# Kernel optimization log

Measured on AMD Instinct MI355X. Metric: run time of the kernel, lower is better.

The kernel has to match this reference:

```python
import math
import jax, jax.numpy as jnp
from jax import lax

D_MODEL = 1024
BATCH = 4
SEQ = 4096
DEPTH = 1

MEM_LEN = 256
D_FF = 2752
MLA_HEADS = 4
MLA_Q_RANK = 384
MLA_KV_RANK = 256
MLA_NOPE = 128
MLA_ROPE = 64
MLA_V = 128
MLA_QK = MLA_NOPE + MLA_ROPE
MLA_WIDTH = MLA_HEADS * MLA_V
SSM_WIDTH = D_MODEL - MLA_WIDTH
SSM_GROUP = 16
SSM_GROUPS = SSM_WIDTH // SSM_GROUP
SSM_STATE = 64
DT_MIN = 1e-3
DT_MAX = 1e-1
XATTN_HEADS = 4
XATTN_HEAD_DIM = 128
XATTN_WIDTH = XATTN_HEADS * XATTN_HEAD_DIM
IN_SPLITS = [MLA_Q_RANK, MLA_Q_RANK + MLA_KV_RANK, MLA_Q_RANK + MLA_KV_RANK + MLA_ROPE]
IN_WIDTH = MLA_Q_RANK + MLA_KV_RANK + MLA_ROPE + SSM_WIDTH
Q_BLOCK = 128
ROPE_THETA = 10000.0
EPS = 1e-6


def rms_norm(x, g):
    xf = x.astype(jnp.float32)
    y = xf * lax.rsqrt(jnp.mean(xf * xf, axis=-1, keepdims=True) + EPS)
    return (y * g.astype(jnp.float32)).astype(x.dtype)


def swiglu(h, w_gate, w_up, w_down):
    return (jax.nn.silu(h @ w_gate) * (h @ w_up)) @ w_down


def rope(x, pos):
    half = x.shape[-1] // 2
    inv = ROPE_THETA ** (-jnp.arange(half, dtype=jnp.float32) / half)
    ang = (pos.astype(jnp.float32)[..., None] * inv)[:, :, None, :]
    cos, sin = jnp.cos(ang), jnp.sin(ang)
    x1 = x[..., :half].astype(jnp.float32)
    x2 = x[..., half:].astype(jnp.float32)
    return jnp.concatenate([x1 * cos - x2 * sin, x2 * cos + x1 * sin], axis=-1).astype(x.dtype)


def causal_block_attention(q, k, v):
    B, S, H, Dk = q.shape
    Dv = v.shape[-1]
    nb = S // Q_BLOCK
    scale = Dk ** -0.5
    qb = q.reshape(B, nb, Q_BLOCK, H, Dk).transpose(1, 0, 2, 3, 4)
    kpos = jnp.arange(S)

    def one_block(args):
        q_blk, i = args
        s = jnp.einsum('bqhd,bkhd->bhqk', q_blk, k).astype(jnp.float32) * scale
        qpos = i * Q_BLOCK + jnp.arange(Q_BLOCK)
        s = jnp.where(qpos[:, None] >= kpos[None, :], s, -jnp.inf)
        p = jax.nn.softmax(s, axis=-1).astype(v.dtype)
        return jnp.einsum('bhqk,bkhd->bqhd', p, v)

    out = lax.map(one_block, (qb, jnp.arange(nb)))
    return out.transpose(1, 0, 2, 3, 4).reshape(B, S, H, Dv)


def mla_mixer(c_q_in, c_kv_in, k_r, pos, q_norm, w_uq, kv_norm, w_ukv, qk_norm_q, qk_norm_k):
    B, S, _ = c_q_in.shape
    c_q = rms_norm(c_q_in, q_norm)
    q = (c_q @ w_uq).reshape(B, S, MLA_HEADS, MLA_QK)
    c_kv = rms_norm(c_kv_in, kv_norm)
    kv = (c_kv @ w_ukv).reshape(B, S, MLA_HEADS, MLA_NOPE + MLA_V)
    k_nope, v = kv[..., :MLA_NOPE], kv[..., MLA_NOPE:]
    k_rope = jnp.broadcast_to(k_r[:, :, None, :], (B, S, MLA_HEADS, MLA_ROPE))
    k = jnp.concatenate([k_nope, k_rope], axis=-1)
    q = rms_norm(q, qk_norm_q)
    k = rms_norm(k, qk_norm_k)
    q = jnp.concatenate([q[..., :MLA_NOPE], rope(q[..., MLA_NOPE:], pos)], axis=-1)
    k = jnp.concatenate([k[..., :MLA_NOPE], rope(k[..., MLA_NOPE:], pos)], axis=-1)
    o = causal_block_attention(q, k, v)
    return o.reshape(B, S, MLA_WIDTH)


def _complex_linear_combine(e1, e2):
    a1r, a1i, b1r, b1i = e1
    a2r, a2i, b2r, b2i = e2
    ar = a2r * a1r - a2i * a1i
    ai = a2r * a1i + a2i * a1r
    br = a2r * b1r - a2i * b1i + b2r
    bi = a2r * b1i + a2i * b1r + b2i
    return (ar, ai, br, bi)


def s5_mixer(u, a_re, a_im, log_dt, b_re, b_im, c_re, c_im, d, w_glu, b_glu):
    B, S, _ = u.shape
    f32 = jnp.float32
    uf = u.astype(f32).reshape(B, S, SSM_GROUPS, SSM_GROUP)
    lr, li = a_re.astype(f32), a_im.astype(f32)
    dt = jnp.exp(log_dt.astype(f32))[:, None]
    decay = jnp.exp(lr * dt)
    ar = decay * jnp.cos(li * dt)
    ai = decay * jnp.sin(li * dt)
    den = lr * lr + li * li
    nr = ar - 1.0
    coef_r = (nr * lr + ai * li) / den
    coef_i = (ai * lr - nr * li) / den
    br, bi = b_re.astype(f32), b_im.astype(f32)
    bbar_r = coef_r[..., None] * br - coef_i[..., None] * bi
    bbar_i = coef_r[..., None] * bi + coef_i[..., None] * br
    bu_r = jnp.einsum('bsgh,gph->bsgp', uf, bbar_r)
    bu_i = jnp.einsum('bsgh,gph->bsgp', uf, bbar_i)
    ar_t = jnp.broadcast_to(ar, bu_r.shape)
    ai_t = jnp.broadcast_to(ai, bu_r.shape)
    _, _, xr, xi = lax.associative_scan(_complex_linear_combine, (ar_t, ai_t, bu_r, bu_i), axis=1)
    y = (jnp.einsum('bsgp,ghp->bsgh', xr, c_re.astype(f32))
         - jnp.einsum('bsgp,ghp->bsgh', xi, c_im.astype(f32))
         + d.astype(f32) * uf)
    y = y.reshape(B, S, SSM_WIDTH)
    g = jax.nn.gelu(y)
    out = g * jax.nn.sigmoid(g @ w_glu.astype(f32) + b_glu.astype(f32))
    return out.astype(u.dtype)


def memory_cross_attention(h, mem, mem_norm, w_q, w_kv, qn, kn, w_o):
    B, S, _ = h.shape
    M = mem.shape[1]
    q = (h @ w_q).reshape(B, S, XATTN_HEADS, XATTN_HEAD_DIM)
    m = rms_norm(mem, mem_norm)
    kv = (m @ w_kv).reshape(B, M, 2, XATTN_HEADS, XATTN_HEAD_DIM)
    k, v = kv[:, :, 0], kv[:, :, 1]
    q = rms_norm(q, qn)
    k = rms_norm(k, kn)
    s = jnp.einsum('bshd,bmhd->bhsm', q, k).astype(jnp.float32) * (XATTN_HEAD_DIM ** -0.5)
    p = jax.nn.softmax(s, axis=-1).astype(v.dtype)
    o = jnp.einsum('bhsm,bmhd->bshd', p, v).reshape(B, S, XATTN_WIDTH)
    return o @ w_o


def setup_inputs(seed: int = 0) -> dict:
    key = jax.random.key(seed)
    ks = iter(jax.random.split(key, 48))
    f32 = jnp.float32

    def nrm(shape):
        return jax.random.normal(next(ks), (DEPTH,) + shape, f32)

    def w(shape, fan_in):
        return nrm(shape) * (fan_in ** -0.5)

    def gain(dim):
        return 1.0 + 0.02 * nrm((dim,))

    x = jax.random.normal(next(ks), (BATCH, SEQ, D_MODEL), f32)
    mem = jax.random.normal(next(ks), (BATCH, MEM_LEN, D_MODEL), f32)
    positions = (jax.random.randint(next(ks), (BATCH, 1), 0, 1024, jnp.int32)
                 + jnp.arange(SEQ, dtype=jnp.int32)[None, :])
    ffn1_norm = gain(D_MODEL)
    ffn1_w_gate = w((D_MODEL, D_FF), D_MODEL)
    ffn1_w_up = w((D_MODEL, D_FF), D_MODEL)
    ffn1_w_down = w((D_FF, D_MODEL), D_FF)
    mix_norm = gain(D_MODEL)
    w_in = w((D_MODEL, IN_WIDTH), D_MODEL)
    mla_q_norm = gain(MLA_Q_RANK)
    mla_w_uq = w((MLA_Q_RANK, MLA_HEADS * MLA_QK), MLA_Q_RANK)
    mla_kv_norm = gain(MLA_KV_RANK)
    mla_w_ukv = w((MLA_KV_RANK, MLA_HEADS * (MLA_NOPE + MLA_V)), MLA_KV_RANK)
    mla_qk_norm_q = gain(MLA_QK)
    mla_qk_norm_k = gain(MLA_QK)
    n = jnp.arange(SSM_STATE, dtype=f32)
    ssm_a_re = -0.5 + 0.01 * nrm((SSM_GROUPS, SSM_STATE))
    ssm_a_im = math.pi * n + 0.01 * nrm((SSM_GROUPS, SSM_STATE))
    ssm_log_dt = jax.random.uniform(next(ks), (DEPTH, SSM_GROUPS), f32, math.log(DT_MIN), math.log(DT_MAX))
    ssm_b_re = nrm((SSM_GROUPS, SSM_STATE, SSM_GROUP)) * (0.5 / SSM_GROUP) ** 0.5
    ssm_b_im = nrm((SSM_GROUPS, SSM_STATE, SSM_GROUP)) * (0.5 / SSM_GROUP) ** 0.5
    ssm_c_re = nrm((SSM_GROUPS, SSM_GROUP, SSM_STATE)) * (0.5 / SSM_STATE) ** 0.5
    ssm_c_im = nrm((SSM_GROUPS, SSM_GROUP, SSM_STATE)) * (0.5 / SSM_STATE) ** 0.5
    ssm_d = nrm((SSM_GROUPS, SSM_GROUP))
    ssm_w_glu = w((SSM_WIDTH, SSM_WIDTH), SSM_WIDTH)
    ssm_b_glu = 0.01 * nrm((SSM_WIDTH,))
    out_norm_mla = gain(MLA_WIDTH)
    out_norm_ssm = gain(SSM_WIDTH)
    w_o = w((MLA_WIDTH + SSM_WIDTH, D_MODEL), MLA_WIDTH + SSM_WIDTH)
    xattn_norm = gain(D_MODEL)
    mem_norm = gain(D_MODEL)
    xattn_w_q = w((D_MODEL, XATTN_WIDTH), D_MODEL)
    xattn_w_kv = w((D_MODEL, 2 * XATTN_WIDTH), D_MODEL)
    xattn_q_norm = gain(XATTN_HEAD_DIM)
    xattn_k_norm = gain(XATTN_HEAD_DIM)
    xattn_w_o = w((XATTN_WIDTH, D_MODEL), XATTN_WIDTH)
    ffn2_norm = gain(D_MODEL)
    ffn2_w_gate = w((D_MODEL, D_FF), D_MODEL)
    ffn2_w_up = w((D_MODEL, D_FF), D_MODEL)
    ffn2_w_down = w((D_FF, D_MODEL), D_FF)
    return {
        'x': x, 'mem': mem, 'positions': positions,
        'ffn1_norm': ffn1_norm, 'ffn1_w_gate': ffn1_w_gate, 'ffn1_w_up': ffn1_w_up, 'ffn1_w_down': ffn1_w_down,
        'mix_norm': mix_norm, 'w_in': w_in,
        'mla_q_norm': mla_q_norm, 'mla_w_uq': mla_w_uq, 'mla_kv_norm': mla_kv_norm, 'mla_w_ukv': mla_w_ukv,
        'mla_qk_norm_q': mla_qk_norm_q, 'mla_qk_norm_k': mla_qk_norm_k,
        'ssm_a_re': ssm_a_re, 'ssm_a_im': ssm_a_im, 'ssm_log_dt': ssm_log_dt,
        'ssm_b_re': ssm_b_re, 'ssm_b_im': ssm_b_im, 'ssm_c_re': ssm_c_re, 'ssm_c_im': ssm_c_im,
        'ssm_d': ssm_d, 'ssm_w_glu': ssm_w_glu, 'ssm_b_glu': ssm_b_glu,
        'out_norm_mla': out_norm_mla, 'out_norm_ssm': out_norm_ssm, 'w_o': w_o,
        'xattn_norm': xattn_norm, 'mem_norm': mem_norm, 'xattn_w_q': xattn_w_q, 'xattn_w_kv': xattn_w_kv,
        'xattn_q_norm': xattn_q_norm, 'xattn_k_norm': xattn_k_norm, 'xattn_w_o': xattn_w_o,
        'ffn2_norm': ffn2_norm, 'ffn2_w_gate': ffn2_w_gate, 'ffn2_w_up': ffn2_w_up, 'ffn2_w_down': ffn2_w_down,
    }


def reference(x, mem, positions,
              ffn1_norm, ffn1_w_gate, ffn1_w_up, ffn1_w_down,
              mix_norm, w_in,
              mla_q_norm, mla_w_uq, mla_kv_norm, mla_w_ukv, mla_qk_norm_q, mla_qk_norm_k,
              ssm_a_re, ssm_a_im, ssm_log_dt, ssm_b_re, ssm_b_im, ssm_c_re, ssm_c_im,
              ssm_d, ssm_w_glu, ssm_b_glu,
              out_norm_mla, out_norm_ssm, w_o,
              xattn_norm, mem_norm, xattn_w_q, xattn_w_kv, xattn_q_norm, xattn_k_norm, xattn_w_o,
              ffn2_norm, ffn2_w_gate, ffn2_w_up, ffn2_w_down):
    for l in range(DEPTH):
        x = x + 0.5 * swiglu(rms_norm(x, ffn1_norm[l]), ffn1_w_gate[l], ffn1_w_up[l], ffn1_w_down[l])
        h = rms_norm(x, mix_norm[l])
        proj = h @ w_in[l]
        c_q_in, c_kv_in, k_r, u = jnp.split(proj, IN_SPLITS, axis=-1)
        y_mla = mla_mixer(c_q_in, c_kv_in, k_r, positions, mla_q_norm[l], mla_w_uq[l],
                          mla_kv_norm[l], mla_w_ukv[l], mla_qk_norm_q[l], mla_qk_norm_k[l])
        y_ssm = s5_mixer(u, ssm_a_re[l], ssm_a_im[l], ssm_log_dt[l], ssm_b_re[l], ssm_b_im[l],
                         ssm_c_re[l], ssm_c_im[l], ssm_d[l], ssm_w_glu[l], ssm_b_glu[l])
        y = jnp.concatenate([rms_norm(y_mla, out_norm_mla[l]), rms_norm(y_ssm, out_norm_ssm[l])], axis=-1)
        x = x + y @ w_o[l]
        x = x + memory_cross_attention(rms_norm(x, xattn_norm[l]), mem, mem_norm[l], xattn_w_q[l],
                                       xattn_w_kv[l], xattn_q_norm[l], xattn_k_norm[l], xattn_w_o[l])
        x = x + 0.5 * swiglu(rms_norm(x, ffn2_norm[l]), ffn2_w_gate[l], ffn2_w_up[l], ffn2_w_down[l])
    return x
```

## Files before the change

kernel.hip:

```cpp
#include <hip/hip_runtime.h>
#include <cstdint>
#include <cstdio>

typedef unsigned short bf16_t;
typedef short bf16x8 __attribute__((ext_vector_type(8)));
typedef short bf16x4 __attribute__((ext_vector_type(4)));
typedef float f32x4 __attribute__((ext_vector_type(4)));
typedef float f32x16 __attribute__((ext_vector_type(16)));
typedef unsigned u32x2 __attribute__((ext_vector_type(2)));
typedef unsigned u32x4 __attribute__((ext_vector_type(4)));

constexpr int BATCH = 4, SEQ = 4096, DM = 1024, T = BATCH * SEQ, MEML = 256, TM = BATCH * MEML;
constexpr int DFF = 2752, DFFP = 2816, NUP = 2 * DFFP;
constexpr int NIN = 1280;
constexpr int PQ = 0, PKR = 384, PKV = 512, PU = 768;
constexpr int QRANK = 384, KVRANK = 256, NH = 4, DQK = 192, DNOPE = 128, DROPE = 64, DV = 128;
constexpr int SSMW = 512, SG = 32, SP = 64;
constexpr float EPS = 1e-6f;
constexpr float LOG2E = 1.4426950408889634f;
constexpr float QSCALE = 0.07216878364870322f * LOG2E;
constexpr float XSCALE = 0.08838834764831845f * LOG2E;

constexpr size_t MiB = 1u << 20;
constexpr size_t WS_CTL = 0;
constexpr size_t WS_W1T = 1 * MiB;
constexpr size_t WS_WD1T = 12 * MiB;
constexpr size_t WS_W2T = 18 * MiB;
constexpr size_t WS_WD2T = 29 * MiB;
constexpr size_t WS_WINT = 35 * MiB;
constexpr size_t WS_WUQT = 38 * MiB;
constexpr size_t WS_WUKVT = 39 * MiB;
constexpr size_t WS_WGLUT = 40 * MiB;
constexpr size_t WS_WOT = 41 * MiB;
constexpr size_t WS_WXQT = 43 * MiB;
constexpr size_t WS_WXKVT = 44 * MiB;
constexpr size_t WS_WXOT = 46 * MiB;
constexpr size_t WS_ROPE = 63 * MiB;
constexpr size_t WS_SS = 67 * MiB;
constexpr size_t WS_SSQ = WS_SS + 256 * 1024;
constexpr size_t WS_SSKR = WS_SSQ + 128 * 1024;
constexpr size_t WS_SSKV = WS_SSKR + 64 * 1024;
constexpr size_t WS_SSY = 68 * MiB;
constexpr size_t WS_SSMEM = WS_SSY + 512 * 1024;
constexpr size_t WS_MEMB = 69 * MiB;
constexpr size_t WS_XK = 71 * MiB;
constexpr size_t WS_XVT = 72 * MiB;
constexpr size_t WS_XV = 73 * MiB;
constexpr size_t WS_XB = 74 * MiB;
constexpr size_t WS_G = 106 * MiB;
constexpr size_t WS_H = 106 * MiB;
constexpr size_t WS_CQ = WS_H;
constexpr size_t WS_CKV = WS_H + 12 * MiB;
constexpr size_t WS_U = WS_H + 20 * MiB;
constexpr size_t WS_KR = WS_H + 36 * MiB;
constexpr size_t WS_Q = WS_H + 40 * MiB;
constexpr size_t WS_K = WS_H + 64 * MiB;
constexpr size_t WS_XQ = WS_Q;
constexpr size_t WS_XO = WS_K;
constexpr size_t WS_KT = 194 * MiB;
constexpr size_t WS_BST = 195 * MiB;
constexpr size_t WS_CMT = 199 * MiB;
constexpr size_t WS_VT = 203 * MiB;
constexpr size_t WS_V = 47 * MiB;
constexpr size_t WS_YCAT = 210 * MiB;
constexpr size_t WS_END = 256 * MiB;

__device__ __forceinline__ unsigned f2bf(float f) { unsigned u = __builtin_bit_cast(unsigned, f); return (u + 0x7fffu + ((u >> 16) & 1u)) >> 16; }
typedef float f32x2_t __attribute__((ext_vector_type(2))); typedef __bf16 bf16x2_t __attribute__((ext_vector_type(2)));
__device__ __forceinline__ unsigned pk2(float lo, float hi) { f32x2_t v = {lo, hi}; bf16x2_t b = __builtin_convertvector(v, bf16x2_t); return __builtin_bit_cast(unsigned, b); }
__device__ __forceinline__ float bf2f(unsigned short b) { return __builtin_bit_cast(float, (unsigned)b << 16); }
__device__ __forceinline__ float wave_sum(float v) {
#pragma unroll
    for (int o = 1; o < 64; o <<= 1) v += __shfl_xor(v, o);
    return v;
}
__device__ __forceinline__ float quad_row_sum(float v) { v += __shfl_xor(v, 16); v += __shfl_xor(v, 32); return v; }
__device__ __forceinline__ void st_bf4(bf16_t* p, f32x4 v) { u32x2 w; w.x = pk2(v[0], v[1]); w.y = pk2(v[2], v[3]); *(u32x2*)p = w; }
__device__ __forceinline__ float dot4(f32x4 v) { return (v[0] * v[0] + v[1] * v[1]) + (v[2] * v[2] + v[3] * v[3]); }

#define LAS __attribute__((address_space(3)))
#define GAS __attribute__((address_space(1)))
struct Params { const void* in[39]; float* out; unsigned char* ws; };
__device__ __forceinline__ const void* karg(int i) {
    unsigned long long p;
    asm volatile("s_load_dwordx2 %0, %1, %2\n\ts_waitcnt lgkmcnt(0)" : "=s"(p) : "s"(__builtin_amdgcn_kernarg_segment_ptr()), "i"(8 * i) : "memory");
    return (const void*)(const GAS void*)p;
}

struct WDesc { const float* W; const float* W2; int ldw; int Ksrc; bf16_t* dst; int N; int K; const float* g; const float* g2; int gsplit; int mode; int ncols_src; int pad; };
__device__ __forceinline__ int src_chunk_col(const WDesc& d, int c, const float*& src) {
    src = d.W;
    switch (d.mode) {
        case 0: return (32 * c < d.ncols_src) ? 32 * c : -1;
        case 1: { const int pn = c >> 3, q = c & 7; const int col = 128 * pn + 32 * (q & 3); if (q >= 4) src = d.W2; return col < d.ncols_src ? col : -1; }
        case 2: { if (c < 12) return 32 * c; if (c < 14) return 640 + 32 * (c - 12); if (c < 16) return -1; if (c < 24) return 384 + 32 * (c - 16); return 704 + 32 * (c - 24); }
        case 3: { const int h = c >> 3, q = c & 7; if (q < 3) return 192 * h + 32 * q; if (q == 3) return 192 * h + 128; if (q == 4) return 192 * h + 96; if (q == 7) return 192 * h + 160; return -1; }
    }
    return -1;
}
constexpr int NWMAT = 12;
__device__ __forceinline__ WDesc get_wdesc(unsigned char* ws, int m) {
#define FI(i) ((const float*)karg(i))
#define WB(off) ((bf16_t*)(ws + (off)))
    switch (m) {
        case 0: return WDesc{FI(4), FI(5), DFF, DM, WB(WS_W1T), NUP, DM, FI(3), FI(3), DM, 1, DFF, 0};
        case 1: return WDesc{FI(36), FI(37), DFF, DM, WB(WS_W2T), NUP, DM, FI(35), FI(35), DM, 1, DFF, 0};
        case 2: return WDesc{FI(6), nullptr, DM, DFF, WB(WS_WD1T), DM, DFFP, nullptr, nullptr, 0, 0, DM, 0};
        case 3: return WDesc{FI(38), nullptr, DM, DFF, WB(WS_WD2T), DM, DFFP, nullptr, nullptr, 0, 0, DM, 0};
        case 4: return WDesc{FI(8), nullptr, 1216, DM, WB(WS_WINT), NIN, DM, FI(7), FI(7), DM, 2, 1216, 0};
        case 5: return WDesc{FI(10), nullptr, 768, QRANK, WB(WS_WUQT), 1024, QRANK, FI(9), FI(9), QRANK, 3, 768, 0};
        case 6: return WDesc{FI(12), nullptr, 1024, KVRANK, WB(WS_WUKVT), 1024, KVRANK, FI(11), FI(11), KVRANK, 0, 1024, 0};
        case 7: return WDesc{FI(23), nullptr, 512, 512, WB(WS_WGLUT), 512, 512, nullptr, nullptr, 0, 0, 512, 0};
        case 8: return WDesc{FI(27), nullptr, DM, DM, WB(WS_WOT), DM, DM, FI(25), FI(26), 512, 0, DM, 0};
        case 9: return WDesc{FI(30), nullptr, 512, DM, WB(WS_WXQT), 512, DM, FI(28), FI(28), DM, 0, 512, 0};
        case 10: return WDesc{FI(31), nullptr, DM, DM, WB(WS_WXKVT), DM, DM, FI(29), FI(29), DM, 0, DM, 0};
        default: return WDesc{FI(34), nullptr, DM, 512, WB(WS_WXOT), DM, 512, nullptr, nullptr, 0, 0, DM, 0};
    }
#undef FI
#undef WB
}
__device__ __forceinline__ int wmat_tiles(int m) {
    switch (m) { case 0: case 1: return (NUP / 64) * (DM / 64); case 2: case 3: return (DM / 64) * (DFFP / 64); case 4: return (NIN / 64) * (DM / 64); case 5: return 16 * (QRANK / 64);
        case 6: return 16 * (KVRANK / 64); case 7: return 64; case 8: return 256; case 9: return 8 * 16; case 10: return 256; default: return 16 * 8; }
}
constexpr int WTILES_TOTAL = 2 * (NUP / 64) * (DM / 64) + 2 * (DM / 64) * (DFFP / 64) + (NIN / 64) * (DM / 64) + 16 * (QRANK / 64) + 16 * (KVRANK / 64) + 64 + 256 + 128 + 256 + 128;
__device__ __forceinline__ void convert_tile_load(const WDesc& d, int nc, int kc, int vtid, float* tile, int& valid) {
    const float* src0; const float* src1; const int c0 = src_chunk_col(d, 2 * nc, src0), c1 = src_chunk_col(d, 2 * nc + 1, src1); const int k0 = 64 * kc;
    valid = (k0 < d.Ksrc) ? ((c0 >= 0 ? 1 : 0) | (c1 >= 0 ? 2 : 0)) : 0;
    if (valid) {
        for (int e = vtid; e < 64 * 64; e += 256) { const int kk = e >> 6, nn = e & 63; const int k = k0 + kk; const int sub = nn >> 5; const int cc = sub ? c1 : c0; const float* src = sub ? src1 : src0;
            float gg = 1.f; if (d.g) gg = (k < d.gsplit) ? d.g[k] : d.g2[k - d.gsplit];
            tile[kk * 65 + nn] = (cc >= 0) ? src[(size_t)k * d.ldw + cc + (nn & 31)] * gg : 0.f; }
    }
}
__device__ __forceinline__ void convert_tile_store(const WDesc& d, int nc, int kc, int vtid, const float* tile, int valid) {
    const int k0 = 64 * kc;
    for (int e = vtid; e < 64 * 8; e += 256) { const int nn = e >> 3, ch = e & 7;
        u32x4 o = {0u, 0u, 0u, 0u};
        if (valid) { o.x = pk2(tile[(8 * ch + 0) * 65 + nn], tile[(8 * ch + 1) * 65 + nn]); o.y = pk2(tile[(8 * ch + 2) * 65 + nn], tile[(8 * ch + 3) * 65 + nn]);
                     o.z = pk2(tile[(8 * ch + 4) * 65 + nn], tile[(8 * ch + 5) * 65 + nn]); o.w = pk2(tile[(8 * ch + 6) * 65 + nn], tile[(8 * ch + 7) * 65 + nn]); }
        *(u32x4*)(d.dst + (size_t)(64 * nc + nn) * d.K + k0 + 8 * ch) = o; }
}
__device__ __forceinline__ void convert_item_wave(const WDesc& d, int nc, int kc, int lane, LAS float* scr) {
    const float* src; const int col0 = src_chunk_col(d, nc, src); const int k0 = 64 * kc, n0 = 32 * nc; const int c = lane & 7;
    if (col0 < 0 || k0 >= d.Ksrc) {
#pragma unroll
        for (int j = 0; j < 4; ++j) { const int n = (lane >> 3) + 8 * j; *(u32x4*)(d.dst + (size_t)(n0 + n) * d.K + k0 + 8 * c) = (u32x4){0u, 0u, 0u, 0u}; }
        return; }
    const float* sp = src + (size_t)(k0 + (lane >> 3)) * d.ldw + col0 + 4 * c;
    f32x4 v[8]; float gg[8];
#pragma unroll
    for (int i = 0; i < 8; ++i) { v[i] = *(const f32x4*)(sp + (size_t)(8 * i) * d.ldw); const int k = k0 + (lane >> 3) + 8 * i; gg[i] = d.g ? ((k < d.gsplit) ? d.g[k] : d.g2[k - d.gsplit]) : 1.f; }
#pragma unroll
    for (int i = 0; i < 8; ++i) { LAS float* w = scr + ((lane >> 3) + 8 * i) * 33 + 4 * c; w[0] = v[i][0] * gg[i]; w[1] = v[i][1] * gg[i]; w[2] = v[i][2] * gg[i]; w[3] = v[i][3] * gg[i]; }
    asm volatile("s_waitcnt lgkmcnt(0)" ::: "memory");
#pragma unroll
    for (int j = 0; j < 4; ++j) { const int n = (lane >> 3) + 8 * j; const LAS float* s = scr + (8 * c) * 33 + n;
        u32x4 o; o.x = pk2(s[0 * 33], s[1 * 33]); o.y = pk2(s[2 * 33], s[3 * 33]); o.z = pk2(s[4 * 33], s[5 * 33]); o.w = pk2(s[6 * 33], s[7 * 33]);
        *(u32x4*)(d.dst + (size_t)(n0 + n) * d.K + k0 + 8 * c) = o; }
    asm volatile("s_waitcnt lgkmcnt(0)" ::: "memory");
}
__device__ __forceinline__ void convert_subset(unsigned mask, int wrank, int nwaves, int lane, LAS float* scr, unsigned char* ws) {
    for (int m = 0; m < NWMAT; ++m) { if (!((mask >> m) & 1u)) continue;
        const WDesc d = get_wdesc(ws, m); const int nt = 2 * wmat_tiles(m), nch = d.N / 32;
        for (int r = wrank; r < nt; r += nwaves) convert_item_wave(d, r % nch, r / nch, lane, scr); }
}
constexpr unsigned WM_P0 = (1u << 0) | (1u << 2) | (1u << 4) | (1u << 5) | (1u << 6) | (1u << 7) | (1u << 10);
constexpr unsigned WM_P6 = (1u << 1) | (1u << 8) | (1u << 9);
constexpr unsigned WM_P8 = (1u << 3) | (1u << 11);
constexpr int NCONV_ITEMS = 2 * WTILES_TOTAL, NROW_ITEMS = T / 8, NMEM_ITEMS = TM / 8, NROPE_ITEMS = T * 32 / 512, NP0_ITEMS = NROW_ITEMS + NMEM_ITEMS + NROPE_ITEMS;
constexpr int CW_Q0 = 64;
__device__ __forceinline__ void row_to_bf16(const float* x, bf16_t* out, float* ss4, int row, int lane) {
    const f32x4* xr = (const f32x4*)(x + (size_t)row * DM) + lane; float s = 0.f;
    unsigned long long* o8 = (unsigned long long*)(out + (size_t)row * DM) + lane;
#pragma unroll
    for (int j = 0; j < 4; ++j) { const f32x4 v = xr[64 * j]; s += dot4(v); o8[64 * j] = (unsigned long long)pk2(v[0], v[1]) | ((unsigned long long)pk2(v[2], v[3]) << 32); }
    s = wave_sum(s);
    if (lane < 4) ss4[row * 4 + lane] = lane == 0 ? s : 0.f;
}
__device__ __forceinline__ void rope_entry(const int* pos, float2* tab, int idx) {
    const int t = idx >> 5, i = idx & 31;
    const double inv = exp2(-(double)i / 32.0 * 13.287712379549449);
    double a = (double)pos[t] * inv; a -= 6.283185307179586 * rint(a / 6.283185307179586);
    float s, c; sincosf((float)a, &s, &c); tab[idx] = make_float2(c, s);
}

__device__ __forceinline__ float rs_from4(const float* ss4, int row, float invc) { const f32x4 s = *(const f32x4*)(ss4 + 4 * row); return rsqrtf(((s[0] + s[1]) + (s[2] + s[3])) * invc + EPS); }

namespace pg8 {
#define PG8_LAS __attribute__((address_space(3)))
constexpr int BM = 256, BK = 64, HALF = 128, HTB = HALF * BK * 2, STAGE_BYTES = 8 * HTB, NXCD = 8, WGM = 8;
__host__ __device__ __forceinline__ int lds_byte(int r, int c) { const int st = (r >> 4) * 2 + (c >> 5), rr = r & 15, cc = c & 31, ob = rr * 64 + cc * 2; return st * 1024 + (ob ^ (((ob >> 9) & 1) << 5)); }
__host__ __device__ __forceinline__ void stage_rc(int b, int& R, int& C) { const int st = b / 1024, sb = b % 1024, swz = sb ^ (((sb >> 9) & 1) << 5); R = (st >> 1) * 16 + swz / 64; C = (st & 1) * 32 + (swz % 64) / 2; }
__host__ __device__ __forceinline__ int perm32(int rho) { const int n = rho >> 4, i = rho & 15; return 8 * (i >> 2) + 4 * n + (i & 3); }
struct Unit { int pm, pn; };
struct Gemm { const bf16_t* A; const bf16_t* Bt; int lda; int K; int M, N; };
struct StaticOrder {
    int nM, nN, nwg, G, c;
    __device__ void init(int M, int N, int G_, int c_) { nM = M / BM; nN = N / BM; nwg = nM * nN; G = G_; c = c_; }
    __device__ bool next(int i, Unit& u) const {
        const long L = (long)i * G + c; if (c < 0 || L >= nwg) return false;
        int wgid = (int)L; { const int q = nwg / NXCD, r = nwg % NXCD, xcd = wgid % NXCD, off = wgid / NXCD; wgid = (xcd < r ? xcd * (q + 1) : r * (q + 1) + (xcd - r) * q) + off; }
        const int nig = WGM * nN, gid = wgid / nig, fm = gid * WGM, gsz = (nM - fm) < WGM ? (nM - fm) : WGM;
        u.pm = fm + ((wgid % nig) % gsz); u.pn = (wgid % nig) / gsz; return true;
    }
};
template <class Epi>
__device__ __forceinline__ void gemm_phase(int tid, PG8_LAS unsigned char* lds, PG8_LAS float* scr, const Gemm g, const StaticOrder& S, const Epi& E) {
    const int wid = __builtin_amdgcn_readfirstlane(tid >> 6), lane = tid & 63, wr = wid >> 2, wc = wid & 3, fr = lane & 15, fq = lane >> 4;
    const int K = g.K, nt = K / BK;
    unsigned voffA[2], voffB[2];
#pragma unroll
    for (int i = 0; i < 2; ++i) { int R, C; stage_rc(tid * 16 + i * 8192, R, C); const int Rb = Epi::PERM ? ((R & ~31) + perm32(R & 31)) : R;
        voffA[i] = (unsigned)(R * g.lda + C) * 2u; voffB[i] = (unsigned)(Rb * K + C) * 2u; }
    const size_t kstep = (size_t)(BK * 2);
    const size_t hstepA = (size_t)HALF * g.lda * 2, hstepB = (size_t)HALF * K * 2;
    const size_t tstepA = 2 * hstepA, tstepB = 2 * hstepB;
    const unsigned ldsw = (unsigned)wid * 1024u;
    const int aoff = lds_byte(wr * 64 + fr, fq * 8), boff = lds_byte(wc * 32 + fr, fq * 8);
#define PG8_SA(b, h) (((b) * 2 + (h)) * HTB)
#define PG8_SB(b, h) ((4 + (b) * 2 + (h)) * HTB)
#define PG8_STAGE(bufoff, gbase, voff) do { _Pragma("unroll") for (int _i = 0; _i < 2; ++_i) \
        __builtin_amdgcn_global_load_lds((const unsigned*)((const char*)(gbase) + (voff)[_i]), (PG8_LAS unsigned*)(lds + (bufoff) + ldsw + _i * 8192), 16, 0, 0); } while (0)
#define PG8_LDA(dst, b, h) do { _Pragma("unroll") for (int m = 0; m < 4; ++m) _Pragma("unroll") for (int k = 0; k < 2; ++k) dst[m][k] = *(const PG8_LAS bf16x8*)(lds + PG8_SA(b, h) + aoff + m * 2048 + k * 1024); } while (0)
#define PG8_LDB(dst, b, h) do { _Pragma("unroll") for (int n = 0; n < 2; ++n) _Pragma("unroll") for (int k = 0; k < 2; ++k) dst[n][k] = *(const PG8_LAS bf16x8*)(lds + PG8_SB(b, h) + boff + n * 2048 + k * 1024); } while (0)
#define PG8_MMA(ai, bj, At, Bt) do { __builtin_amdgcn_s_setprio(1); _Pragma("unroll") for (int m = 0; m < 4; ++m) _Pragma("unroll") for (int n = 0; n < 2; ++n) _Pragma("unroll") for (int k = 0; k < 2; ++k) \
        acc[ai][bj][m][n] = __builtin_amdgcn_mfma_f32_16x16x32_bf16(Bt[n][k], At[m][k], acc[ai][bj][m][n], 0, 0, 0); __builtin_amdgcn_s_setprio(0); } while (0)
#define PG8_WAIT_V(n) asm volatile("s_waitcnt vmcnt(" #n ")" ::: "memory")
#define PG8_WAIT_L(n) asm volatile("s_waitcnt lgkmcnt(" #n ")" ::: "memory")
#define PG8_BAR __builtin_amdgcn_s_barrier()
#define PG8_SCHED __builtin_amdgcn_sched_barrier(0)
    Unit cur, nxt; int ui = 0;
    if (!S.next(0, cur)) return;
    f32x4 acc[2][2][4][2];
#pragma unroll
    for (int a = 0; a < 2; ++a)
#pragma unroll
        for (int b = 0; b < 2; ++b)
#pragma unroll
            for (int m = 0; m < 4; ++m)
#pragma unroll
                for (int n = 0; n < 2; ++n) acc[a][b][m][n] = (f32x4){0.f, 0.f, 0.f, 0.f};
    bf16x8 At[4][2], B0[2][2], B1[2][2];
    const char* cA = (const char*)g.A + (size_t)cur.pm * tstepA; const char* cB = (const char*)g.Bt + (size_t)cur.pn * tstepB;
    PG8_STAGE(PG8_SB(0, 0), cB, voffB); PG8_STAGE(PG8_SB(0, 1), cB + hstepB, voffB); PG8_STAGE(PG8_SA(0, 0), cA, voffA); PG8_STAGE(PG8_SA(0, 1), cA + hstepA, voffA);
    if (wr == 1) PG8_BAR;
    PG8_WAIT_V(2); PG8_BAR;
    PG8_STAGE(PG8_SB(1, 0), cB + kstep, voffB); PG8_STAGE(PG8_SA(1, 0), cA + kstep, voffA); PG8_STAGE(PG8_SB(1, 1), cB + hstepB + kstep, voffB);
    PG8_WAIT_V(6); PG8_BAR;
    for (;;) {
        const bool has_next = S.next(ui + 1, nxt);
        const char* nA = has_next ? (const char*)g.A + (size_t)nxt.pm * tstepA : cA; const char* nB = has_next ? (const char*)g.Bt + (size_t)nxt.pn * tstepB : cB;
#pragma unroll 1
        for (int t = 0; t < nt; t += 2) {
            const bool last = (t == nt - 2);
            const char* a1 = cA + (size_t)(t + 1) * kstep;
            const char* a2 = last ? nA : cA + (size_t)(t + 2) * kstep; const char* b2 = last ? nB : cB + (size_t)(t + 2) * kstep;
            const char* a3 = a2 + kstep; const char* b3 = b2 + kstep;
            if constexpr (Epi::HAS_MID) { if (t == E.tmid) { int t2 = tid; asm volatile("" : "+v"(t2)); E.mid(acc, cur, wr, t2 & 15); } }
            PG8_LDB(B0, 0, 0); PG8_LDB(B1, 0, 1); PG8_SCHED; PG8_LDA(At, 0, 0); PG8_STAGE(PG8_SA(1, 1), a1 + hstepA, voffA);
            PG8_WAIT_V(8); PG8_WAIT_L(0); PG8_BAR; PG8_MMA(0, 0, At, B0); PG8_MMA(0, 1, At, B1); PG8_BAR; PG8_SCHED;
            PG8_LDA(At, 0, 1); PG8_STAGE(PG8_SB(0, 0), b2, voffB); PG8_STAGE(PG8_SB(0, 1), b2 + hstepB, voffB); PG8_STAGE(PG8_SA(0, 0), a2, voffA);
            PG8_WAIT_V(8); PG8_WAIT_L(0); PG8_BAR; PG8_MMA(1, 0, At, B0); PG8_MMA(1, 1, At, B1); PG8_BAR; PG8_SCHED;
            PG8_LDB(B0, 1, 0); PG8_LDB(B1, 1, 1); PG8_SCHED; PG8_LDA(At, 1, 0); PG8_STAGE(PG8_SA(0, 1), a2 + hstepA, voffA);
            PG8_WAIT_V(8); PG8_WAIT_L(0); PG8_BAR; PG8_MMA(0, 0, At, B0); PG8_MMA(0, 1, At, B1); PG8_BAR; PG8_SCHED;
            PG8_LDA(At, 1, 1); PG8_STAGE(PG8_SB(1, 0), b3, voffB); PG8_STAGE(PG8_SB(1, 1), b3 + hstepB, voffB); PG8_STAGE(PG8_SA(1, 0), a3, voffA);
            PG8_WAIT_V(8); PG8_WAIT_L(0); PG8_BAR; PG8_MMA(1, 0, At, B0); PG8_MMA(1, 1, At, B1); PG8_BAR; PG8_SCHED;
        }
        if (wr == 0) PG8_BAR;
        { int t2 = tid; asm volatile("" : "+v"(t2)); const int efr = t2 & 15, efq = (t2 >> 4) & 3;
          E(acc, cur, wr, wc, efr, efq, scr); }
        if (!has_next) break;
#pragma unroll
        for (int a = 0; a < 2; ++a)
#pragma unroll
            for (int b = 0; b < 2; ++b)
#pragma unroll
                for (int m = 0; m < 4; ++m)
#pragma unroll
                    for (int n = 0; n < 2; ++n) acc[a][b][m][n] = (f32x4){0.f, 0.f, 0.f, 0.f};
        cur = nxt; cA = nA; cB = nB; ++ui;
        if (wr == 1) PG8_BAR;
    }
    PG8_WAIT_V(0);
    PG8_BAR;
#undef PG8_SA
#undef PG8_SB
#undef PG8_STAGE
#undef PG8_LDA
#undef PG8_LDB
#undef PG8_MMA
#undef PG8_WAIT_V
#undef PG8_WAIT_L
#undef PG8_BAR
#undef PG8_SCHED
}
}

typedef f32x4 Acc[2][2][4][2];
#define PROW(ai, m) (u.pm * 256 + (ai) * 128 + wr * 64 + (m) * 16 + fr)
#define EPI_FOR_AM _Pragma("unroll") for (int ai = 0; ai < 2; ++ai) _Pragma("unroll") for (int m = 0; m < 4; ++m)
#define EPI_FENCE asm volatile("" ::: "memory")
__device__ __forceinline__ u32x4 pack8(f32x4 a, f32x4 b) { u32x4 w; w.x = pk2(a[0], a[1]); w.y = pk2(a[2], a[3]); w.z = pk2(b[0], b[1]); w.w = pk2(b[2], b[3]); return w; }
template <int NV> __device__ __forceinline__ void xch_rows(float (&v)[2][4][NV], LAS float* scr, int wr, int wc, int fr, int fq) {
    EPI_FOR_AM {
#pragma unroll
        for (int k = 0; k < NV; ++k) { const float t = quad_row_sum(v[ai][m][k]); if (fq == 0) scr[((ai * 128 + wr * 64 + m * 16 + fr) * 4 + wc) * NV + k] = t; } }
    asm volatile("s_waitcnt lgkmcnt(0)" ::: "memory"); __builtin_amdgcn_s_barrier(); asm volatile("" ::: "memory");
    EPI_FOR_AM { const LAS float* p = scr + (ai * 128 + wr * 64 + m * 16 + fr) * 4 * NV;
#pragma unroll
        for (int k = 0; k < NV; ++k) v[ai][m][k] = (p[k] + p[NV + k]) + (p[2 * NV + k] + p[3 * NV + k]); }
}
__device__ __forceinline__ float silu_mul(float g, float u) { return g / (1.f + __expf(-g)) * u; }

#define EB16(off) ((bf16_t*)(ws + (off)))
#define EF32(off) ((float*)(ws + (off)))
#define EFI(i) ((const float*)karg(i))
template <int FFN> struct PEpiUp {
    static constexpr bool PERM = true, HAS_MID = false; int tmid; unsigned char* ws;
    __device__ __forceinline__ void operator()(Acc& acc, const pg8::Unit& u, int wr, int wc, int fr, int fq, LAS float*) const {
        const float* ss = EF32(WS_SS); bf16_t* H = EB16(WS_H);
        EPI_FOR_AM { const int r = PROW(ai, m); const float rs = rs_from4(ss, r, 1.f / DM); f32x4 h0, h1;
#pragma unroll
            for (int i = 0; i < 4; ++i) { h0[i] = silu_mul(acc[ai][0][m][0][i] * rs, acc[ai][1][m][0][i] * rs); h1[i] = silu_mul(acc[ai][0][m][1][i] * rs, acc[ai][1][m][1][i] * rs); }
            *(u32x4*)(H + (size_t)r * DFFP + 128 * u.pn + 32 * wc + 8 * fq) = pack8(h0, h1); }
    }
};
__device__ __forceinline__ void unpack8(u32x4 w, f32x4& a, f32x4& b) { a[0] = __builtin_bit_cast(float, w.x << 16); a[1] = __builtin_bit_cast(float, w.x & 0xffff0000u); a[2] = __builtin_bit_cast(float, w.y << 16); a[3] = __builtin_bit_cast(float, w.y & 0xffff0000u);
    b[0] = __builtin_bit_cast(float, w.z << 16); b[1] = __builtin_bit_cast(float, w.z & 0xffff0000u); b[2] = __builtin_bit_cast(float, w.w << 16); b[3] = __builtin_bit_cast(float, w.w & 0xffff0000u); }
template <int MODE> struct PEpiRes {
    static constexpr bool PERM = true, HAS_MID = false; int tmid; unsigned char* ws;
    __device__ __forceinline__ void operator()(Acc& acc, const pg8::Unit& u, int wr, int wc, int fr, int fq, LAS float* scr) const {
        bf16_t* xb = EB16(WS_XB); float* ssout = EF32(WS_SS); const float alpha = (MODE == 1) ? 1.f : 0.5f;
        float part[2][4][1];
        EPI_FOR_AM { const int r = PROW(ai, m); float s = 0.f;
#pragma unroll
            for (int bj = 0; bj < 2; ++bj) { const size_t off = (size_t)r * DM + 256 * u.pn + 128 * bj + 32 * wc + 8 * fq; f32x4 r0, r1;
                if (MODE == 0) { const float* x = EFI(0); r0 = *(const f32x4*)(x + off); r1 = *(const f32x4*)(x + off + 4); } else unpack8(*(const u32x4*)(xb + off), r0, r1);
                const f32x4 v0 = r0 + acc[ai][bj][m][0] * alpha, v1 = r1 + acc[ai][bj][m][1] * alpha;
                if (MODE == 2) { float* out = (float*)karg(39); *(f32x4*)(out + off) = v0; *(f32x4*)(out + off + 4) = v1; }
                else { *(u32x4*)(xb + off) = pack8(v0, v1); s += dot4(v0) + dot4(v1); } }
            part[ai][m][0] = s; EPI_FENCE; }
        if (MODE != 2) { xch_rows<1>(part, scr, wr, wc, fr, fq); if (wc == 0 && fq == 0) EPI_FOR_AM ssout[PROW(ai, m) * 4 + u.pn] = part[ai][m][0]; }
    }
};
struct PEpiWo {
    static constexpr bool PERM = true, HAS_MID = true; int tmid; unsigned char* ws;
    __device__ __forceinline__ void rsv(int row, float& rm, float& rsm) const { const float* ssy = EF32(WS_SSY); const f32x4 a = *(const f32x4*)(ssy + 8 * row), b = *(const f32x4*)(ssy + 8 * row + 4);
        rm = rsqrtf(((a[0] + a[1]) + (a[2] + a[3])) * (1.f / 512) + EPS); rsm = rsqrtf((b[0] + b[1]) * (1.f / 512) + EPS); }
    __device__ __forceinline__ void mid(Acc& acc, const pg8::Unit& u, int wr, int fr) const {
        EPI_FOR_AM { float rm, rsm; rsv(PROW(ai, m), rm, rsm); const float q = rm / rsm;
#pragma unroll
            for (int bj = 0; bj < 2; ++bj)
#pragma unroll
                for (int n = 0; n < 2; ++n) acc[ai][bj][m][n] = acc[ai][bj][m][n] * q; }
    }
    __device__ __forceinline__ void operator()(Acc& acc, const pg8::Unit& u, int wr, int wc, int fr, int fq, LAS float* scr) const {
        bf16_t* xb = EB16(WS_XB); float* ssout = EF32(WS_SS);
        float part[2][4][1];
        EPI_FOR_AM { const int r = PROW(ai, m); float rm, rsm; rsv(r, rm, rsm); float s = 0.f;
#pragma unroll
            for (int bj = 0; bj < 2; ++bj) { const size_t off = (size_t)r * DM + 256 * u.pn + 128 * bj + 32 * wc + 8 * fq; f32x4 r0, r1; unpack8(*(const u32x4*)(xb + off), r0, r1);
                const f32x4 v0 = r0 + acc[ai][bj][m][0] * rsm, v1 = r1 + acc[ai][bj][m][1] * rsm; *(u32x4*)(xb + off) = pack8(v0, v1); s += dot4(v0) + dot4(v1); }
            part[ai][m][0] = s; EPI_FENCE; }
        xch_rows<1>(part, scr, wr, wc, fr, fq); if (wc == 0 && fq == 0) EPI_FOR_AM ssout[PROW(ai, m) * 4 + u.pn] = part[ai][m][0];
    }
};
struct PEpiIn {
    static constexpr bool PERM = true, HAS_MID = false; int tmid; unsigned char* ws;
    __device__ __forceinline__ void operator()(Acc& acc, const pg8::Unit& u, int wr, int wc, int fr, int fq, LAS float* scr) const {
        const float* ss = EF32(WS_SS); float* ssq = EF32(WS_SSQ); float* sskr = EF32(WS_SSKR); float* sskv = EF32(WS_SSKV);
        float part[2][4][2];
        EPI_FOR_AM { const int r = PROW(ai, m); const float rs = rs_from4(ss, r, 1.f / DM);
#pragma unroll
            for (int bj = 0; bj < 2; ++bj) { const f32x4 v0 = acc[ai][bj][m][0] * rs, v1 = acc[ai][bj][m][1] * rs; const int c = 128 * bj + 32 * wc + 8 * fq; bf16_t* dst = nullptr;
                if (u.pn == 0) dst = EB16(WS_CQ) + (size_t)r * QRANK + c;
                else if (u.pn == 1) { if (bj == 0) dst = EB16(WS_CQ) + (size_t)r * QRANK + 256 + c; else if (wc < 2) dst = EB16(WS_KR) + (size_t)r * 64 + (c - 128); }
                else if (u.pn == 2) dst = EB16(WS_CKV) + (size_t)r * KVRANK + c;
                else dst = EB16(WS_U) + (size_t)r * SSMW + 256 * (u.pn - 3) + c;
                if (dst) *(u32x4*)dst = pack8(v0, v1);
                part[ai][m][bj] = dot4(v0) + dot4(v1); } }
        if (u.pn < 3) {
            if (u.pn == 1 && wc >= 2) EPI_FOR_AM part[ai][m][1] = 0.f;
            xch_rows<2>(part, scr, wr, wc, fr, fq);
            if (wc == 0 && fq == 0) EPI_FOR_AM { const int r = PROW(ai, m);
                if (u.pn == 0) ssq[2 * r] = part[ai][m][0] + part[ai][m][1];
                else if (u.pn == 1) { ssq[2 * r + 1] = part[ai][m][0]; sskr[r] = part[ai][m][1]; }
                else sskv[r] = part[ai][m][0] + part[ai][m][1]; } }
    }
};
struct PEpiQ {
    static constexpr bool PERM = true, HAS_MID = false; int tmid; unsigned char* ws;
    __device__ __forceinline__ void operator()(Acc& acc, const pg8::Unit& u, int wr, int wc, int fr, int fq, LAS float* scr) const {
        const float* ssq = EF32(WS_SSQ); bf16_t* Q = EB16(WS_Q); const float2* tab = (const float2*)(ws + WS_ROPE);
        float part[2][4][1];
        EPI_FOR_AM { const int r = PROW(ai, m); const float rs = rsqrtf((ssq[2 * r] + ssq[2 * r + 1]) * (1.f / QRANK) + EPS); float s = 0.f;
#pragma unroll
            for (int bj = 0; bj < 2; ++bj)
#pragma unroll
                for (int n = 0; n < 2; ++n) { acc[ai][bj][m][n] = acc[ai][bj][m][n] * rs; s += dot4(acc[ai][bj][m][n]); }
            part[ai][m][0] = s; }
        xch_rows<1>(part, scr, wr, wc, fr, fq);
        const float* gq = EFI(13);
        EPI_FOR_AM { const int r = PROW(ai, m); const float rh = rsqrtf(part[ai][m][0] * (1.f / DQK) + EPS) * QSCALE;
            bf16_t* qp = Q + (size_t)r * (NH * DQK) + DQK * u.pn;
            if (wc < 3) { const f32x4 g0 = *(const f32x4*)(gq + 32 * wc + 8 * fq), g1 = *(const f32x4*)(gq + 32 * wc + 8 * fq + 4);
                *(u32x4*)(qp + 32 * wc + 8 * fq) = pack8(acc[ai][0][m][0] * g0 * rh, acc[ai][0][m][1] * g1 * rh);
                if (wc == 0) { const f32x4 h0 = *(const f32x4*)(gq + 96 + 8 * fq), h1 = *(const f32x4*)(gq + 96 + 8 * fq + 4);
                    *(u32x4*)(qp + 96 + 8 * fq) = pack8(acc[ai][1][m][0] * h0 * rh, acc[ai][1][m][1] * h1 * rh); }
            } else { f32x4 o1[2], o2[2];
#pragma unroll
                for (int n = 0; n < 2; ++n) { const f32x4 g1 = *(const f32x4*)(gq + 128 + 8 * fq + 4 * n), g2 = *(const f32x4*)(gq + 160 + 8 * fq + 4 * n);
#pragma unroll
                    for (int i = 0; i < 4; ++i) { const float2 cs = tab[(size_t)r * 32 + 8 * fq + 4 * n + i]; const float x1 = acc[ai][0][m][n][i] * g1[i] * rh, x2 = acc[ai][1][m][n][i] * g2[i] * rh;
                        o1[n][i] = x1 * cs.x - x2 * cs.y; o2[n][i] = x2 * cs.x + x1 * cs.y; } }
                *(u32x4*)(qp + 128 + 8 * fq) = pack8(o1[0], o1[1]); *(u32x4*)(qp + 160 + 8 * fq) = pack8(o2[0], o2[1]); } EPI_FENCE; }
    }
};
template <bool WITH_VT> struct PEpiKV {
    static constexpr bool PERM = true, HAS_MID = false; int tmid; unsigned char* ws;
    __device__ __forceinline__ void operator()(Acc& acc, const pg8::Unit& u, int wr, int wc, int fr, int fq, LAS float* scr) const {
        const float* sskv = EF32(WS_SSKV); const float* sskr = EF32(WS_SSKR); const float2* tab = (const float2*)(ws + WS_ROPE); const bf16_t* krb = EB16(WS_KR); bf16_t* K = EB16(WS_K); bf16_t* V = EB16(WS_V); bf16_t* Vt = EB16(WS_VT);
        float part[2][4][1];
        EPI_FOR_AM { const int r = PROW(ai, m); const float rs = rsqrtf(sskv[r] * (1.f / KVRANK) + EPS);
#pragma unroll
            for (int bj = 0; bj < 2; ++bj)
#pragma unroll
                for (int n = 0; n < 2; ++n) acc[ai][bj][m][n] = acc[ai][bj][m][n] * rs;
            part[ai][m][0] = dot4(acc[ai][0][m][0]) + dot4(acc[ai][0][m][1]); }
        xch_rows<1>(part, scr, wr, wc, fr, fq);
        const float* gk = EFI(14);
        EPI_FOR_AM { const int r = PROW(ai, m); const float rk = rsqrtf((part[ai][m][0] + sskr[r]) * (1.f / DQK) + EPS);
            bf16_t* kp = K + (size_t)r * (NH * DQK) + DQK * u.pn;
            const f32x4 g0 = *(const f32x4*)(gk + 32 * wc + 8 * fq), g1 = *(const f32x4*)(gk + 32 * wc + 8 * fq + 4);
            *(u32x4*)(kp + 32 * wc + 8 * fq) = pack8(acc[ai][0][m][0] * g0 * rk, acc[ai][0][m][1] * g1 * rk);
            *(u32x4*)(V + (size_t)r * 512 + 128 * u.pn + 32 * wc + 8 * fq) = pack8(acc[ai][1][m][0], acc[ai][1][m][1]);
            if (WITH_VT) { const int b = r / SEQ, t = r % SEQ;
#pragma unroll
                for (int n = 0; n < 2; ++n)
#pragma unroll
                    for (int i = 0; i < 4; ++i) Vt[((size_t)(b * NH + u.pn) * DV + 32 * wc + 8 * fq + 4 * n + i) * SEQ + t] = (bf16_t)f2bf(acc[ai][1][m][n][i]); }
            const int idx = 8 * wc + 2 * fq; const bf16_t* kr = krb + (size_t)r * 64;
            const unsigned a1 = *(const unsigned*)(kr + idx), a2 = *(const unsigned*)(kr + 32 + idx); const f32x4 cs = *(const f32x4*)((const float*)tab + ((size_t)r * 32 + idx) * 2);
            const float x1a = bf2f((unsigned short)(a1 & 0xffff)) * gk[128 + idx] * rk, x1b = bf2f((unsigned short)(a1 >> 16)) * gk[129 + idx] * rk;
            const float x2a = bf2f((unsigned short)(a2 & 0xffff)) * gk[160 + idx] * rk, x2b = bf2f((unsigned short)(a2 >> 16)) * gk[161 + idx] * rk;
            *(unsigned*)(kp + 128 + idx) = pk2(x1a * cs[0] - x2a * cs[1], x1b * cs[2] - x2b * cs[3]);
            *(unsigned*)(kp + 160 + idx) = pk2(x2a * cs[0] + x1a * cs[1], x2b * cs[2] + x1b * cs[3]); EPI_FENCE; }
    }
};
struct PEpiGlu {
    static constexpr bool PERM = true, HAS_MID = false; int tmid; unsigned char* ws;
    __device__ __forceinline__ void operator()(Acc& acc, const pg8::Unit& u, int wr, int wc, int fr, int fq, LAS float* scr) const {
        const bf16_t* G = EB16(WS_G); const float* bias = EFI(24); bf16_t* ycat = EB16(WS_YCAT); float* ssy = EF32(WS_SSY);
        float part[2][4][1];
        EPI_FOR_AM { const int r = PROW(ai, m); float s = 0.f;
#pragma unroll
            for (int bj = 0; bj < 2; ++bj) { const int col = 256 * u.pn + 128 * bj + 32 * wc + 8 * fq; const bf16x8 gb = *(const bf16x8*)(G + (size_t)r * SSMW + col); f32x4 o[2];
#pragma unroll
                for (int n = 0; n < 2; ++n) { const f32x4 bv = *(const f32x4*)(bias + col + 4 * n);
#pragma unroll
                    for (int i = 0; i < 4; ++i) { const float g = bf2f((unsigned short)gb[4 * n + i]); o[n][i] = g / (1.f + __expf(-(acc[ai][bj][m][n][i] + bv[i]))); } s += dot4(o[n]); }
                *(u32x4*)(ycat + (size_t)r * DM + 512 + col) = pack8(o[0], o[1]); }
            part[ai][m][0] = s; }
        xch_rows<1>(part, scr, wr, wc, fr, fq); if (wc == 0 && fq == 0) EPI_FOR_AM ssy[PROW(ai, m) * 8 + 4 + u.pn] = part[ai][m][0];
    }
};
struct PEpiXQ {
    static constexpr bool PERM = true, HAS_MID = false; int tmid; unsigned char* ws;
    __device__ __forceinline__ void operator()(Acc& acc, const pg8::Unit& u, int wr, int wc, int fr, int fq, LAS float* scr) const {
        const float* ss = EF32(WS_SS); bf16_t* XQ = EB16(WS_XQ);
        float part[2][4][2];
        EPI_FOR_AM { const int r = PROW(ai, m); const float rs = rs_from4(ss, r, 1.f / DM);
#pragma unroll
            for (int bj = 0; bj < 2; ++bj) { acc[ai][bj][m][0] = acc[ai][bj][m][0] * rs; acc[ai][bj][m][1] = acc[ai][bj][m][1] * rs; part[ai][m][bj] = dot4(acc[ai][bj][m][0]) + dot4(acc[ai][bj][m][1]); } }
        xch_rows<2>(part, scr, wr, wc, fr, fq);
        const float* gq = EFI(32);
        const f32x4 g0 = *(const f32x4*)(gq + 32 * wc + 8 * fq), g1 = *(const f32x4*)(gq + 32 * wc + 8 * fq + 4);
        EPI_FOR_AM { const int r = PROW(ai, m);
#pragma unroll
            for (int bj = 0; bj < 2; ++bj) { const float rh = rsqrtf(part[ai][m][bj] * (1.f / 128) + EPS) * XSCALE;
                *(u32x4*)(XQ + (size_t)r * 512 + 256 * u.pn + 128 * bj + 32 * wc + 8 * fq) = pack8(acc[ai][bj][m][0] * g0 * rh, acc[ai][bj][m][1] * g1 * rh); } }
    }
};
template <bool WITH_VT> struct PEpiMemKV {
    static constexpr bool PERM = true, HAS_MID = false; int tmid; unsigned char* ws;
    __device__ __forceinline__ void operator()(Acc& acc, const pg8::Unit& u, int wr, int wc, int fr, int fq, LAS float* scr) const {
        const float* ss = EF32(WS_SSMEM); bf16_t* XK = EB16(WS_XK); bf16_t* XV = EB16(WS_XV); bf16_t* XVt = EB16(WS_XVT);
        float part[2][4][2];
        EPI_FOR_AM { const int r = PROW(ai, m); const float rs = rs_from4(ss, r, 1.f / DM);
#pragma unroll
            for (int bj = 0; bj < 2; ++bj) { acc[ai][bj][m][0] = acc[ai][bj][m][0] * rs; acc[ai][bj][m][1] = acc[ai][bj][m][1] * rs; part[ai][m][bj] = dot4(acc[ai][bj][m][0]) + dot4(acc[ai][bj][m][1]); } }
        if (u.pn < 2) {
            xch_rows<2>(part, scr, wr, wc, fr, fq);
            const float* gk = EFI(33);
            const f32x4 g0 = *(const f32x4*)(gk + 32 * wc + 8 * fq), g1 = *(const f32x4*)(gk + 32 * wc + 8 * fq + 4);
            EPI_FOR_AM { const int r = PROW(ai, m);
#pragma unroll
                for (int bj = 0; bj < 2; ++bj) { const float rh = rsqrtf(part[ai][m][bj] * (1.f / 128) + EPS);
                    *(u32x4*)(XK + (size_t)r * 512 + 256 * u.pn + 128 * bj + 32 * wc + 8 * fq) = pack8(acc[ai][bj][m][0] * g0 * rh, acc[ai][bj][m][1] * g1 * rh); } }
        } else {
            EPI_FOR_AM { const int r = PROW(ai, m), b = r / MEML, mm = r % MEML;
#pragma unroll
                for (int bj = 0; bj < 2; ++bj) { const int c0 = 256 * (u.pn - 2) + 128 * bj + 32 * wc + 8 * fq;
                    *(u32x4*)(XV + (size_t)r * 512 + c0) = pack8(acc[ai][bj][m][0], acc[ai][bj][m][1]);
                    if (WITH_VT) {
#pragma unroll
                        for (int n = 0; n < 2; ++n)
#pragma unroll
                            for (int i = 0; i < 4; ++i) { const int c = c0 + 4 * n + i, h = c >> 7, d = c & 127; XVt[((size_t)(b * NH + h) * 128 + d) * MEML + mm] = (bf16_t)f2bf(acc[ai][bj][m][n][i]); } } } }
        }
    }
};
template <int DK, int DVv, bool CAUSAL> __device__ __forceinline__ void attn_simple_vb(int qblk, int bh, int vtid, const bf16_t* Q, const bf16_t* K, const bf16_t* Vt, bf16_t* O, float* ssout, int ldq, int ldk, int ldo, int ssld, int Sq, int Skv) {
    const int lane = vtid & 63, w = vtid >> 6, c = lane & 31, hi = lane >> 5;
    const int b = bh / NH, h = bh % NH, q0 = 128 * qblk + 32 * w;
    const bf16_t* qp = Q + (size_t)(b * Sq + q0 + c) * ldq + h * DK + 8 * hi;
    f32x16 o[DVv / 32];
#pragma unroll
    for (int d = 0; d < DVv / 32; ++d)
#pragma unroll
        for (int r = 0; r < 16; ++r) o[d][r] = 0.f;
    float m = -1e30f, l = 0.f;
    const int ntile = CAUSAL ? (q0 / 32 + 1) : (Skv / 32);
    const bf16_t* kbase = K + (size_t)(b * Skv) * ldk + h * DK + 8 * hi;
    const bf16_t* vbase = Vt + (size_t)bh * DVv * Skv;
    for (int tt = 0; tt < ntile; ++tt) {
        const int key0 = 32 * tt;
        f32x16 p;
#pragma unroll
        for (int r = 0; r < 16; ++r) p[r] = 0.f;
        const bf16_t* kp = kbase + (size_t)(key0 + c) * ldk;
#pragma unroll
        for (int s = 0; s < DK / 16; ++s) { const bf16x8 kf = *(const bf16x8*)(kp + 16 * s); const bf16x8 qf = *(const bf16x8*)(qp + 16 * s); p = __builtin_amdgcn_mfma_f32_32x32x16_bf16(kf, qf, p, 0, 0, 0); }
        if (CAUSAL && tt == ntile - 1) {
#pragma unroll
            for (int r = 0; r < 16; ++r) { const int key = key0 + (r & 3) + 8 * (r >> 2) + 4 * hi; if (key > q0 + c) p[r] = -INFINITY; }
        }
        float tm = p[0];
#pragma unroll
        for (int r = 1; r < 16; ++r) tm = fmaxf(tm, p[r]);
        tm = fmaxf(tm, __shfl_xor(tm, 32));
        const float mn = fmaxf(m, tm), alpha = exp2f(m - mn); m = mn;
        float ps = 0.f;
#pragma unroll
        for (int r = 0; r < 16; ++r) { p[r] = exp2f(p[r] - mn); ps += p[r]; }
        l = l * alpha + ps;
        bf16x8 pf[2];
#pragma unroll
        for (int s = 0; s < 2; ++s)
#pragma unroll
            for (int j = 0; j < 8; ++j) pf[s][j] = (short)f2bf(p[8 * s + j]);
#pragma unroll
        for (int d = 0; d < DVv / 32; ++d) {
#pragma unroll
            for (int r = 0; r < 16; ++r) o[d][r] *= alpha;
            const bf16_t* vp = vbase + (size_t)(32 * d + c) * Skv + key0 + 4 * hi;
#pragma unroll
            for (int s = 0; s < 2; ++s) { const bf16x4 v0 = *(const bf16x4*)(vp + 16 * s), v1 = *(const bf16x4*)(vp + 16 * s + 8);
                const bf16x8 vf = {v0[0], v0[1], v0[2], v0[3], v1[0], v1[1], v1[2], v1[3]};
                o[d] = __builtin_amdgcn_mfma_f32_32x32x16_bf16(vf, pf[s], o[d], 0, 0, 0); }
        }
    }
    l += __shfl_xor(l, 32); const float il = 1.f / l; float ss = 0.f;
    bf16_t* op = O + (size_t)(b * Sq + q0 + c) * ldo + h * DVv;
#pragma unroll
    for (int d = 0; d < DVv / 32; ++d)
#pragma unroll
        for (int g = 0; g < 4; ++g) { f32x4 v = {o[d][4 * g] * il, o[d][4 * g + 1] * il, o[d][4 * g + 2] * il, o[d][4 * g + 3] * il}; ss += dot4(v); st_bf4(op + 32 * d + 8 * g + 4 * hi, v); }
    if (ssout) { ss += __shfl_xor(ss, 32); if (hi == 0) ssout[(size_t)(b * Sq + q0 + c) * ssld + h] = ss; }
}

__device__ __forceinline__ void ssm_seq_wave(int bg, int p, const bf16_t* proj, const float* a_re, const float* a_im, const float* log_dt, const float* b_re, const float* b_im, const float* c_re, const float* c_im, const float* dd, bf16_t* G) {
    const int b = bg / SG, g = bg % SG;
    const float lr = a_re[g * SP + p], li = a_im[g * SP + p], dt = expf(log_dt[g]);
    const float decay = expf(lr * dt); float sn, cs; sincosf(li * dt, &sn, &cs);
    const float ar = decay * cs, ai = decay * sn, den = lr * lr + li * li, nr = ar - 1.f;
    const float cr = (nr * lr + ai * li) / den, ci = (ai * lr - nr * li) / den;
    float bbr[16], bbi[16], ccr[16], cci[16];
#pragma unroll
    for (int h = 0; h < 16; ++h) { const float br = b_re[(g * SP + p) * 16 + h], bi = b_im[(g * SP + p) * 16 + h]; bbr[h] = cr * br - ci * bi; bbi[h] = cr * bi + ci * br;
        ccr[h] = c_re[(g * 16 + h) * SP + p]; cci[h] = c_im[(g * 16 + h) * SP + p]; }
    const float dmy = dd[g * 16 + (p & 15)];
    float xr = 0.f, xi = 0.f;
    for (int t = 0; t < SEQ; ++t) {
        const bf16_t* up = proj + (size_t)(b * SEQ + t) * SSMW + g * 16;
        const bf16x8 u0 = *(const bf16x8*)up, u1 = *(const bf16x8*)(up + 8);
        float u[16];
#pragma unroll
        for (int h = 0; h < 8; ++h) { u[h] = bf2f((unsigned short)u0[h]); u[8 + h] = bf2f((unsigned short)u1[h]); }
        float bur = 0.f, bui = 0.f;
#pragma unroll
        for (int h = 0; h < 16; ++h) { bur += bbr[h] * u[h]; bui += bbi[h] * u[h]; }
        const float nxr = ar * xr - ai * xi + bur, nxi = ar * xi + ai * xr + bui; xr = nxr; xi = nxi;
        float ymine = 0.f;
#pragma unroll
        for (int h = 0; h < 16; ++h) { float v = wave_sum(xr * ccr[h] - xi * cci[h]); if ((p & 15) == h) ymine = v + dmy * u[h]; }
        if (p < 16) { const float y = ymine; const float gl = 0.5f * y * (1.f + tanhf(0.7978845608028654f * (y + 0.044715f * y * y * y)));
            G[(size_t)(b * SEQ + t) * SSMW + g * 16 + p] = (bf16_t)f2bf(gl); }
    }
}
namespace att {
typedef short v4i16_t __attribute__((ext_vector_type(4)));
__device__ __forceinline__ unsigned voff_b(unsigned row, unsigned ch) { return 256u * row + 16u * (ch ^ (((row & 3u) << 2) | ((row >> 2) & 3u))); }
template <int DK> struct Cfg { static constexpr int KB = 64 * DK * 2, VB = 64 * 128 * 2, STG = KB + VB, NPK = KB / 1024, NP = STG / 1024, NPW = NP / 8; };
template <int DK> __device__ __forceinline__ void stage_tile(LAS unsigned char* stg, const bf16_t* Kg, int ldk, const bf16_t* Vg, int ldv, int kt, int wid, int lane) {
    typedef Cfg<DK> C;
#pragma unroll
    for (int i = 0; i < C::NPW; ++i) { const int pi = wid * C::NPW + i;
        const bf16_t* src;
        if (pi < C::NPK) src = Kg + (size_t)(64 * kt + lane) * ldk + 8 * pi;
        else { const unsigned pv = pi - C::NPK, row = 4 * pv + (lane >> 4), chs = lane & 15, ch = chs ^ (((row & 3u) << 2) | ((row >> 2) & 3u)); src = Vg + (size_t)(64 * kt + row) * ldv + 8 * ch; }
        __builtin_amdgcn_global_load_lds((const unsigned*)src, (LAS unsigned*)(stg + pi * 1024), 16, 0, 0); }
}
template <int DK, bool CAUSAL> __device__ __forceinline__ void attn_wg(int tid, LAS unsigned char* ring, const bf16_t* Qbh, int ldq, const bf16_t* Kbh, int ldk, const bf16_t* Vbh, int ldv, bf16_t* Obh, int ldo, float* ssout, int ssld, int qrow_w, int nt_w, int nt_max) {
    typedef Cfg<DK> C; constexpr float THR = 8.f;
    const int lane = tid & 63, wid = __builtin_amdgcn_readfirstlane(tid >> 6), c = lane & 31, hi = lane >> 5;
    stage_tile<DK>(ring, Kbh, ldk, Vbh, ldv, 0, wid, lane);
    if (nt_max > 1) stage_tile<DK>(ring + C::STG, Kbh, ldk, Vbh, ldv, 1, wid, lane);
    bf16x8 qf[DK / 16];
    { const bf16_t* qp = Qbh + (size_t)(qrow_w + c) * ldq + 8 * hi;
#pragma unroll
      for (int s = 0; s < DK / 16; ++s) qf[s] = *(const bf16x8*)(qp + 16 * s); }
    f32x16 o[4];
#pragma unroll
    for (int d = 0; d < 4; ++d)
#pragma unroll
        for (int r = 0; r < 16; ++r) o[d][r] = 0.f;
    float m = -1e30f, l = 0.f;
    const int qrow = qrow_w + c;
    const unsigned q4 = (lane & 15) >> 2, p4 = lane & 3, blk = (lane >> 4) & 1, cl = 2 * blk + (p4 >> 1);
    const unsigned vbase0 = 256u * (4 * hi + q4) + 16u * (cl ^ (unsigned)hi) + 8u * (p4 & 1), vbase1 = 2048u + 256u * (4 * hi + q4) + 16u * (cl ^ (2u + (unsigned)hi)) + 8u * (p4 & 1);
    f32x16 zero16;
#pragma unroll
    for (int r = 0; r < 16; ++r) zero16[r] = 0.f;
    int st = 0;
    for (int t = 0; t < nt_max; ++t) {
        if (t + 1 < nt_max) asm volatile("s_waitcnt vmcnt(%0)" :: "n"(C::NPW) : "memory"); else asm volatile("s_waitcnt vmcnt(0)" ::: "memory");
        asm volatile("s_waitcnt lgkmcnt(0)" ::: "memory"); __builtin_amdgcn_s_barrier(); asm volatile("" ::: "memory");
        if (t + 2 < nt_max) { const int st2 = (st == 0) ? 2 : st - 1; stage_tile<DK>(ring + st2 * C::STG, Kbh, ldk, Vbh, ldv, t + 2, wid, lane); }
        if (t < nt_w) {
            LAS unsigned char* stg = ring + st * C::STG;
            f32x16 p0, p1;
            { const LAS unsigned char* kp = stg + hi * 1024 + c * 16; bf16x8 ka[4], kb[4];
#define ATT_KLD(dst, s) do { dst[0] = *(const LAS bf16x8*)(kp + (s) * 2048); dst[1] = *(const LAS bf16x8*)(kp + (s) * 2048 + 512); dst[2] = *(const LAS bf16x8*)(kp + (s) * 2048 + 2048); dst[3] = *(const LAS bf16x8*)(kp + (s) * 2048 + 2560); } while (0)
#define ATT_MM(k, s) do { p0 = __builtin_amdgcn_mfma_f32_32x32x16_bf16(k[0], qf[s], p0, 0, 0, 0); p1 = __builtin_amdgcn_mfma_f32_32x32x16_bf16(k[1], qf[s], p1, 0, 0, 0); \
                          p0 = __builtin_amdgcn_mfma_f32_32x32x16_bf16(k[2], qf[(s) + 1], p0, 0, 0, 0); p1 = __builtin_amdgcn_mfma_f32_32x32x16_bf16(k[3], qf[(s) + 1], p1, 0, 0, 0); } while (0)
#define ATT_SB __builtin_amdgcn_sched_barrier(0)
              ATT_KLD(ka, 0); ATT_SB; ATT_KLD(kb, 2); ATT_SB;
              p0 = __builtin_amdgcn_mfma_f32_32x32x16_bf16(ka[0], qf[0], zero16, 0, 0, 0); p1 = __builtin_amdgcn_mfma_f32_32x32x16_bf16(ka[1], qf[0], zero16, 0, 0, 0);
              p0 = __builtin_amdgcn_mfma_f32_32x32x16_bf16(ka[2], qf[1], p0, 0, 0, 0); p1 = __builtin_amdgcn_mfma_f32_32x32x16_bf16(ka[3], qf[1], p1, 0, 0, 0); ATT_SB;
              ATT_KLD(ka, 4); ATT_SB; ATT_MM(kb, 2); ATT_SB;
              ATT_KLD(kb, 6); ATT_SB; ATT_MM(ka, 4); ATT_SB;
              if (DK == 192) { ATT_KLD(ka, 8); ATT_SB; ATT_MM(kb, 6); ATT_SB; ATT_KLD(kb, 10); ATT_SB; ATT_MM(ka, 8); ATT_SB; ATT_MM(kb, 10); ATT_SB; }
              else { ATT_MM(kb, 6); ATT_SB; }
            }
            if (CAUSAL && (64 * t + 63 > qrow_w)) {
#pragma unroll
                for (int r = 0; r < 16; ++r) { const int key = 64 * t + (r & 3) + 8 * (r >> 2) + 4 * hi; if (key > qrow) p0[r] = -INFINITY; if (key + 32 > qrow) p1[r] = -INFINITY; } }
            float tm = fmaxf(p0[0], p1[0]);
#pragma unroll
            for (int r = 1; r < 16; ++r) tm = fmaxf(tm, fmaxf(p0[r], p1[r]));
            tm = fmaxf(tm, __shfl_xor(tm, 32));
            if (__any(tm > m + THR)) {
                const float mn = fmaxf(m, tm), alpha = __builtin_amdgcn_exp2f(m - mn); m = mn; l *= alpha;
#pragma unroll
                for (int d0 = 0; d0 < 4; ++d0)
#pragma unroll
                    for (int r = 0; r < 16; ++r) o[d0][r] *= alpha; }
            float ps = 0.f;
#pragma unroll
            for (int r = 0; r < 16; ++r) { p0[r] = __builtin_amdgcn_exp2f(p0[r] - m); p1[r] = __builtin_amdgcn_exp2f(p1[r] - m); ps += p0[r] + p1[r]; }
            l += ps;
            bf16x8 pf[4];
#pragma unroll
            for (int ks = 0; ks < 4; ++ks) { u32x4 w;
                if (ks < 2) { w.x = pk2(p0[8 * ks], p0[8 * ks + 1]); w.y = pk2(p0[8 * ks + 2], p0[8 * ks + 3]); w.z = pk2(p0[8 * ks + 4], p0[8 * ks + 5]); w.w = pk2(p0[8 * ks + 6], p0[8 * ks + 7]); }
                else { const int b = 8 * (ks - 2); w.x = pk2(p1[b], p1[b + 1]); w.y = pk2(p1[b + 2], p1[b + 3]); w.z = pk2(p1[b + 4], p1[b + 5]); w.w = pk2(p1[b + 6], p1[b + 7]); }
                pf[ks] = __builtin_bit_cast(bf16x8, w); }
            { const LAS unsigned char* vt = stg + C::KB; v4i16_t va[8], vb[8];
#define ATT_VLD(dst, d0) do { _Pragma("unroll") for (int ks = 0; ks < 4; ++ks) { \
                  dst[2 * ks] = __builtin_amdgcn_ds_read_tr16_b64_v4i16((LAS v4i16_t*)(vt + vbase0 + 64u * ((unsigned)(d0) ^ q4) + 4096u * ks)); \
                  dst[2 * ks + 1] = __builtin_amdgcn_ds_read_tr16_b64_v4i16((LAS v4i16_t*)(vt + vbase1 + 64u * ((unsigned)(d0) ^ q4) + 4096u * ks)); } } while (0)
#define ATT_PV(v, d0) do { _Pragma("unroll") for (int ks = 0; ks < 4; ++ks) { const bf16x8 vf = {v[2 * ks][0], v[2 * ks][1], v[2 * ks][2], v[2 * ks][3], v[2 * ks + 1][0], v[2 * ks + 1][1], v[2 * ks + 1][2], v[2 * ks + 1][3]}; \
                  o[d0] = __builtin_amdgcn_mfma_f32_32x32x16_bf16(vf, pf[ks], o[d0], 0, 0, 0); } } while (0)
              ATT_VLD(va, 0); ATT_SB; ATT_VLD(vb, 1); ATT_SB; ATT_PV(va, 0); ATT_SB; ATT_VLD(va, 2); ATT_SB; ATT_PV(vb, 1); ATT_SB; ATT_VLD(vb, 3); ATT_SB; ATT_PV(va, 2); ATT_SB; ATT_PV(vb, 3); ATT_SB;
            }
        }
        st = (st == 2) ? 0 : st + 1;
    }
    l += __shfl_xor(l, 32); const float il = 1.f / l; float ss = 0.f;
    bf16_t* op = Obh + (size_t)(qrow_w + c) * ldo;
#pragma unroll
    for (int d = 0; d < 4; ++d)
#pragma unroll
        for (int g = 0; g < 4; ++g) { f32x4 v = {o[d][4 * g] * il, o[d][4 * g + 1] * il, o[d][4 * g + 2] * il, o[d][4 * g + 3] * il}; ss += dot4(v); st_bf4(op + 32 * d + 8 * g + 4 * hi, v); }
    if (ssout) { ss += __shfl_xor(ss, 32); if (hi == 0) ssout[(size_t)(qrow_w + c) * ssld] = ss; }
    asm volatile("s_waitcnt lgkmcnt(0)" ::: "memory"); __builtin_amdgcn_s_barrier(); asm volatile("" ::: "memory");
}
}

constexpr int NTHREADS_C = 512;
constexpr int SSM_UL = 0, SSM_UL_STRIDE = 1040, SSM_KTL = 66560, SSM_SL = SSM_KTL + 16384, SSM_XPL = 140288, SSM_XP_STRIDE = 272;
__device__ __forceinline__ void pow_entry(float lr, float li, double dt, int n, float& re, float& im) {
    double a = (double)li * dt * (double)n; a -= 6.283185307179586 * rint(a * 0.15915494309189535); float sn, cs; __sincosf((float)a, &sn, &cs); const float mag = __expf((float)((double)lr * dt * (double)n)); re = mag * cs; im = mag * sn;
}
__device__ __forceinline__ void ssm_tables_item(int item, int tid, unsigned char* ldsb, unsigned char* ws) {
    const int g = item >> 3, part = item & 7;
    float2* pw = (float2*)ldsb;
    float2* bb = pw + 64 * 33;
    float2* cc = bb + 64 * 16;
    const float* a_re = EFI(15); const float* a_im = EFI(16); const float* log_dt = EFI(17);
    const double dt = exp((double)log_dt[g]);
    for (int e = tid; e < 64 * 33; e += NTHREADS_C) { const int p = e / 33, n = e % 33; float re, im; pow_entry(a_re[g * SP + p], a_im[g * SP + p], dt, n, re, im); pw[e] = make_float2(re, im); }
    { const float* b_re = EFI(18); const float* b_im = EFI(19);
      for (int e = tid; e < 64 * 16; e += NTHREADS_C) { const int p = e >> 4, h = e & 15; const float lr = a_re[g * SP + p], li = a_im[g * SP + p];
        float ar, ai; pow_entry(lr, li, dt, 1, ar, ai); const float den = lr * lr + li * li, nr = ar - 1.f;
        const float cr = (nr * lr + ai * li) / den, ci = (ai * lr - nr * li) / den; const float br = b_re[(g * SP + p) * 16 + h], bi = b_im[(g * SP + p) * 16 + h];
        bb[e] = make_float2(cr * br - ci * bi, cr * bi + ci * br); } }
    { const float* c_re = EFI(20); const float* c_im = EFI(21);
      for (int e = tid; e < 16 * 64; e += NTHREADS_C) cc[e] = make_float2(c_re[g * 16 * SP + e], c_im[g * 16 * SP + e]); }
    __syncthreads();
    if (part < 4) {
        const int hh = tid & 255, h = hh >> 4, h2 = hh & 15, tau0 = 8 * part + 4 * (tid >> 8);
        float acc[4];
#pragma unroll
        for (int j = 0; j < 4; ++j) acc[j] = 0.f;
        for (int p = 0; p < 64; ++p) { const float2 b = bb[p * 16 + h2], cv = cc[h * 64 + p];
#pragma unroll
            for (int j = 0; j < 4; ++j) { const float2 w = pw[p * 33 + tau0 + j]; const float wr = w.x * b.x - w.y * b.y, wi = w.x * b.y + w.y * b.x; acc[j] += cv.x * wr - cv.y * wi; } }
        if (tau0 == 0 && h == h2) acc[0] += EFI(22)[g * 16 + h];
        bf16_t* KT = EB16(WS_KT) + (size_t)g * 8192;
#pragma unroll
        for (int j = 0; j < 4; ++j) KT[((tau0 + j) * 16 + h) * 16 + h2] = (bf16_t)f2bf(acc[j]);
    } else if (part < 6) {
        bf16_t* BsT = EB16(WS_BST) + (size_t)g * 65536; const int k = tid, s = k >> 4, h2 = k & 15;
        for (int n = 64 * (part - 4); n < 64 * (part - 3); ++n) { const int p = n & 63; const float2 w = pw[p * 33 + 31 - s], b = bb[p * 16 + h2];
            const float v = (n < 64) ? (w.x * b.x - w.y * b.y) : (w.x * b.y + w.y * b.x); BsT[n * 512 + k] = (bf16_t)f2bf(v); }
    } else {
        bf16_t* CmT = EB16(WS_CMT) + (size_t)g * 65536; const int k = tid & 127, p = k & 63;
        for (int j = 0; j < 64; ++j) { const int n = 256 * (part - 6) + (tid >> 7) + 4 * j, t = n >> 4, h = n & 15; const float2 w = pw[p * 33 + t + 1], cv = cc[h * 64 + p];
            const float v = (k < 64) ? (cv.x * w.x - cv.y * w.y) : -(cv.x * w.y + cv.y * w.x); CmT[n * 128 + k] = (bf16_t)f2bf(v); }
    }
    __syncthreads();
}
__device__ __forceinline__ float gelu_tanh(float y) { const float z = 0.7978845608028654f * (y + 0.044715f * y * y * y); return y / (1.f + __expf(-2.f * z)); }
__device__ __forceinline__ void ssm_unit(int bg, int tid, LAS unsigned char* L, unsigned char* ws) {
    const int b = bg >> 5, g = bg & 31, lane = tid & 63, wid = __builtin_amdgcn_readfirstlane(tid >> 6), fr = lane & 15, fq = lane >> 4;
    const bf16_t* U = EB16(WS_U) + (size_t)b * SEQ * SSMW + g * 16;
    const bf16_t* BsT = EB16(WS_BST) + (size_t)g * 65536; const bf16_t* CmT = EB16(WS_CMT) + (size_t)g * 65536;
    bf16_t* Gout = EB16(WS_G) + (size_t)b * SEQ * SSMW + g * 16;
    { const u32x4* src = (const u32x4*)(EB16(WS_KT) + (size_t)g * 8192); LAS u32x4* dst = (LAS u32x4*)(L + SSM_KTL); dst[tid] = src[tid]; dst[tid + NTHREADS_C] = src[tid + NTHREADS_C]; }
    float xr = 0.f, xi = 0.f, Ar = 0.f, Ai = 0.f;
    if (wid == 0) pow_entry(EFI(15)[g * SP + lane], EFI(16)[g * SP + lane], exp((double)EFI(17)[g]), 32, Ar, Ai);
    const int tl0 = wid, tl1 = 15 - wid, tl2 = 16 + wid, tl3 = 31 - wid;
#define SSM_T(tt) ((tt) == 0 ? tl0 : (tt) == 1 ? tl1 : (tt) == 2 ? tl2 : tl3)
    bf16x8 cfr[4][4];
#pragma unroll
    for (int ks = 0; ks < 4; ++ks)
#pragma unroll
        for (int tt = 0; tt < 4; ++tt) cfr[ks][tt] = *(const bf16x8*)(CmT + (size_t)(SSM_T(tt) * 16 + fr) * 128 + 32 * ks + 8 * fq);
#pragma unroll 1
    for (int hf = 0; hf < 2; ++hf) {
#pragma unroll
        for (int i = 0; i < 4; ++i) { const int row = tid + NTHREADS_C * i; const u32x4* s = (const u32x4*)(U + (size_t)(hf * 2048 + row) * SSMW); LAS unsigned char* d = L + SSM_UL + (row >> 5) * SSM_UL_STRIDE + (row & 31) * 32;
            const u32x4 v0 = s[0], v1 = s[1]; *(LAS u32x4*)d = v0; *(LAS u32x4*)(d + 16) = v1; }
        __syncthreads();
        { f32x4 sacc[4]; bf16x8 bfr[16];
#pragma unroll
          for (int ks = 0; ks < 16; ++ks) bfr[ks] = *(const bf16x8*)(BsT + (size_t)(16 * wid + fr) * 512 + 32 * ks + 8 * fq);
#pragma unroll
          for (int mf = 0; mf < 4; ++mf) sacc[mf] = (f32x4){0.f, 0.f, 0.f, 0.f};
#pragma unroll
          for (int ks = 0; ks < 16; ++ks) {
#pragma unroll
              for (int mf = 0; mf < 4; ++mf) { const bf16x8 afr = *(const LAS bf16x8*)(L + SSM_UL + (16 * mf + fr) * SSM_UL_STRIDE + (2 * ks + (fq >> 1)) * 32 + (fq & 1) * 16);
                  sacc[mf] = __builtin_amdgcn_mfma_f32_16x16x32_bf16(bfr[ks], afr, sacc[mf], 0, 0, 0); } }
#pragma unroll
          for (int mf = 0; mf < 4; ++mf) *(LAS f32x4*)(L + SSM_SL + ((16 * mf + fr) * 128 + 16 * wid + 4 * fq) * 4) = sacc[mf]; }
        __syncthreads();
        if (wid == 0) { const LAS float* S = (const LAS float*)(L + SSM_SL);
#pragma unroll 1
            for (int c0 = 0; c0 < 64; c0 += 8) { float sr[8], si[8];
#pragma unroll
                for (int i = 0; i < 8; ++i) { sr[i] = S[(c0 + i) * 128 + lane]; si[i] = S[(c0 + i) * 128 + 64 + lane]; }
#pragma unroll
                for (int i = 0; i < 8; ++i) { LAS bf16_t* xp = (LAS bf16_t*)(L + SSM_XPL + (c0 + i) * SSM_XP_STRIDE); xp[lane] = (bf16_t)f2bf(xr); xp[64 + lane] = (bf16_t)f2bf(xi);
                    const float nr = Ar * xr - Ai * xi + sr[i], ni = Ar * xi + Ai * xr + si[i]; xr = nr; xi = ni; } } }
        f32x4 acc[4][4];
#pragma unroll
        for (int tt = 0; tt < 4; ++tt)
#pragma unroll
            for (int mf = 0; mf < 4; ++mf) acc[tt][mf] = (f32x4){0.f, 0.f, 0.f, 0.f};
#pragma unroll 2
        for (int ks = 0; ks < 16; ++ks) { if (2 * ks > tl3) break;
            bf16x8 afr[4];
#pragma unroll
            for (int mf = 0; mf < 4; ++mf) afr[mf] = *(const LAS bf16x8*)(L + SSM_UL + (16 * mf + fr) * SSM_UL_STRIDE + (2 * ks + (fq >> 1)) * 32 + (fq & 1) * 16);
#pragma unroll
            for (int tt = 0; tt < 4; ++tt) { const int t = SSM_T(tt);
                if (2 * ks <= t) { const int tau = t - 2 * ks - (fq >> 1); bf16x8 bfr = {0, 0, 0, 0, 0, 0, 0, 0};
                    if (tau >= 0) bfr = *(const LAS bf16x8*)(L + SSM_KTL + ((tau * 16 + fr) * 16 + 8 * (fq & 1)) * 2);
#pragma unroll
                    for (int mf = 0; mf < 4; ++mf) acc[tt][mf] = __builtin_amdgcn_mfma_f32_16x16x32_bf16(bfr, afr[mf], acc[tt][mf], 0, 0, 0); } } }
        __syncthreads();
#pragma unroll
        for (int ks = 0; ks < 4; ++ks) { bf16x8 afr[4];
#pragma unroll
            for (int mf = 0; mf < 4; ++mf) afr[mf] = *(const LAS bf16x8*)(L + SSM_XPL + (16 * mf + fr) * SSM_XP_STRIDE + (32 * ks + 8 * fq) * 2);
#pragma unroll
            for (int tt = 0; tt < 4; ++tt) {
#pragma unroll
                for (int mf = 0; mf < 4; ++mf) acc[tt][mf] = __builtin_amdgcn_mfma_f32_16x16x32_bf16(cfr[ks][tt], afr[mf], acc[tt][mf], 0, 0, 0); } }
#pragma unroll
        for (int tt = 0; tt < 4; ++tt) { const int t = SSM_T(tt);
#pragma unroll
            for (int mf = 0; mf < 4; ++mf) { f32x4 v = acc[tt][mf];
#pragma unroll
                for (int i = 0; i < 4; ++i) v[i] = gelu_tanh(v[i]);
                st_bf4(Gout + (size_t)(hf * 2048 + (16 * mf + fr) * 32 + t) * SSMW + 4 * fq, v); } }
        __syncthreads();
    }
#undef SSM_T
}

constexpr int NWAVES = 8, NTHREADS = NWAVES * 64;
constexpr int RING_BYTES = 131072, LDSCTL_OFF = RING_BYTES, MISC_OFF = LDSCTL_OFF + 320, SCR_OFF = RING_BYTES + 1024, LDS_BYTES = 163840;
constexpr size_t CTL_ZERO_BYTES = 64 * 1024;
constexpr int CW_BAR = 1024;
#define RLX_AGENT __ATOMIC_RELAXED, __HIP_MEMORY_SCOPE_AGENT
#define XB_TMO      128
#define XB_XCNT(j)  (256  + 64 * (j))
#define XB_XSUB(j)  (1280 + 64 * (j))
#define XB_XGEN(j)  (2304 + 64 * (j))
#define XB_TOP      3328
#define XB_TOPGEN   3392
#define XCD_BAR_WORDS 3456
#define XB_SPIN_CAP (1u << 24)
static_assert((CW_BAR + XCD_BAR_WORDS) * 4 <= (int)CTL_ZERO_BYTES, "barrier words inside the memset region");
__device__ __forceinline__ unsigned xb_ld(unsigned* p)              { return __hip_atomic_load(p, __ATOMIC_RELAXED, __HIP_MEMORY_SCOPE_AGENT); }
__device__ __forceinline__ unsigned xb_add(unsigned* p, unsigned v) { return __hip_atomic_fetch_add(p, v, __ATOMIC_RELAXED, __HIP_MEMORY_SCOPE_AGENT); }
__device__ __forceinline__ unsigned xb_xcc_id() { return (unsigned)__builtin_amdgcn_s_getreg((3 << 11) | 20) & 0xFu; }
#define XB_SPIN(cond, bar) do { unsigned _sp = 0; while (cond) { __builtin_amdgcn_s_sleep(1); \
    if ((++_sp & 255u) == 0u) { if (xb_ld(&(bar)[XB_TMO])) break; if (_sp > XB_SPIN_CAP) { atomicAdd(&(bar)[XB_TMO], 1u); break; } } } } while (0)
struct XcdBarrier { unsigned* bar; unsigned x; volatile LAS unsigned* st; };
__device__ __forceinline__ XcdBarrier xcd_barrier_post(unsigned* bar, volatile LAS unsigned* st) {
    XcdBarrier b; b.bar = bar; b.x = xb_xcc_id(); b.st = st;
    if (threadIdx.x == 0) (void)xb_add(&bar[XB_XCNT(b.x)], 1u);
    return b;
}
__device__ __forceinline__ void xcd_barrier_complete(unsigned* bar, unsigned x, unsigned& nloc, unsigned& nx) {
    const unsigned G = gridDim.x * gridDim.y * gridDim.z;
    unsigned sum, cnt, mine, sp = 0u;
    for (;;) {
        sum = 0u; cnt = 0u; mine = 0u;
#pragma unroll
        for (unsigned j = 0; j < 16; ++j) { const unsigned c = xb_ld(&bar[XB_XCNT(j)]); sum += c; cnt += (c > 0u) ? 1u : 0u; mine = (j == x) ? c : mine; }
        if (sum == G) break;
        __builtin_amdgcn_s_sleep(1);
        if ((++sp & 255u) == 0u) { if (xb_ld(&bar[XB_TMO])) break; if (sp > XB_SPIN_CAP) { atomicAdd(&bar[XB_TMO], 1u); break; } }
    }
    nloc = mine > 0u ? mine : 1u; nx = cnt > 0u ? cnt : 1u;
}
__device__ __forceinline__ void xcd_barrier(const XcdBarrier& b) {
    asm volatile("s_waitcnt vmcnt(0)" ::: "memory");
    __syncthreads();
    if (threadIdx.x == 0) {
        unsigned* bar = b.bar;
        __builtin_amdgcn_s_waitcnt(0);
        unsigned nloc = b.st[0], nx = b.st[1];
        if (nloc == 0u) { xcd_barrier_complete(bar, b.x, nloc, nx); b.st[0] = nloc; b.st[1] = nx; }
        const unsigned old = xb_add(&bar[XB_XSUB(b.x)], 1u);
        const unsigned gen = old / nloc;
        if (old + 1u == (gen + 1u) * nloc) {
            __builtin_amdgcn_fence(__ATOMIC_RELEASE, "agent");
            asm volatile("s_waitcnt vmcnt(0)" ::: "memory");
            const unsigned og = xb_add(&bar[XB_TOP], 1u);
            const unsigned tg = og / nx;
            if (og + 1u == (tg + 1u) * nx) xb_add(&bar[XB_TOPGEN], 1u);
            else XB_SPIN(xb_ld(&bar[XB_TOPGEN]) == tg, bar);
            __builtin_amdgcn_fence(__ATOMIC_ACQUIRE, "agent");
            xb_add(&bar[XB_XGEN(b.x)], 1u);
            asm volatile("s_waitcnt vmcnt(0)" ::: "memory");
        } else {
            XB_SPIN(xb_ld(&bar[XB_XGEN(b.x)]) == gen, bar);
            __builtin_amdgcn_fence(__ATOMIC_ACQUIRE, "agent");
            asm volatile("s_waitcnt vmcnt(0)" ::: "memory");
        }
    }
    __syncthreads();
}

constexpr int REP5A = 1, REP5S = 1; constexpr int REP0 = 1; constexpr int REP1 = 1; constexpr int REP2 = 1; constexpr int REP3 = 1; constexpr int REP4 = 1; constexpr int REP5 = 1; constexpr int REP6 = 1; constexpr int REP7 = 1; constexpr int REP8 = 1; constexpr int REP9 = 1; constexpr int REP10 = 1; constexpr int REP11 = 1;
#define FI(i) ((const float*)karg(i))
#define KOUT() ((float*)karg(39))
#define KWS() ((unsigned char*)karg(40))
#define B16(off) ((bf16_t*)(ws + (off)))
#define F32(off) ((float*)(ws + (off)))
#define PHASE_IDS() int tid = threadIdx.x; asm volatile("" : "+v"(tid)); const int lane = tid & 63, wave = __builtin_amdgcn_readfirstlane(tid >> 6), half = tid >> 8, vtid = tid & 255; \
    const int G = gridDim.x, bid = blockIdx.x; unsigned char* ws = KWS(); (void)lane; (void)wave; (void)half; (void)vtid; (void)G; (void)bid; (void)ws
#define FOR_VB(vb, n) for (int vb = 2 * bid + half; vb < (n); vb += 2 * G)
#define RING ((LAS unsigned char*)lds)
#define SCR ((LAS float*)(lds + SCR_OFF))
__global__ void __launch_bounds__(NTHREADS, 2) fwd_megakernel(Params P) {
    extern __shared__ __attribute__((aligned(16))) unsigned char lds[];
    { const int tid0 = threadIdx.x; for (int u = tid0; u < (LDS_BYTES - LDSCTL_OFF) / 4; u += NTHREADS) ((unsigned*)(lds + LDSCTL_OFF))[u] = 0u; }
    __syncthreads();
    XcdBarrier bar = xcd_barrier_post((unsigned*)(KWS() + WS_CTL) + CW_BAR, (volatile LAS unsigned*)(lds + MISC_OFF) + 8);
#define GRID_BAR() xcd_barrier(bar)

#pragma unroll 1
    for (int rep = 0; rep < REP0; ++rep) {
    { PHASE_IDS();
        LAS float* scr = (LAS float*)(lds + wave * 8448);
        convert_subset(WM_P0, bid * NWAVES + wave, G * NWAVES, lane, scr, ws);
        for (int idx = bid * NWAVES + wave; idx < NP0_ITEMS; idx += G * NWAVES) {
            if (idx < NROW_ITEMS) { const int r0 = 8 * idx; const float* x = FI(0);
#pragma unroll 2
                for (int j = 0; j < 8; ++j) row_to_bf16(x, B16(WS_XB), F32(WS_SS), r0 + j, lane); }
            else if (idx < NROW_ITEMS + NMEM_ITEMS) { const int r0 = 8 * (idx - NROW_ITEMS); const float* mem = FI(1);
                for (int j = 0; j < 8; ++j) row_to_bf16(mem, B16(WS_MEMB), F32(WS_SSMEM), r0 + j, lane); }
            else { const int e0 = 512 * (idx - NROW_ITEMS - NMEM_ITEMS); const int* pos = (const int*)karg(2);
                for (int j = 0; j < 8; ++j) rope_entry(pos, (float2*)(ws + WS_ROPE), e0 + 64 * j + lane); }
        }
    }
    GRID_BAR(); }
#pragma unroll 1
    for (int rep = 0; rep < REP1; ++rep) {
    { PHASE_IDS(); pg8::Gemm g{B16(WS_XB), B16(WS_W1T), DM, DM, T, NUP}; pg8::StaticOrder S; S.init(T, NUP, G, bid);
      const PEpiUp<1> e{0, ws}; pg8::gemm_phase(tid, RING, SCR, g, S, e); }
    GRID_BAR(); }
#pragma unroll 1
    for (int rep = 0; rep < REP2; ++rep) {
    { PHASE_IDS(); pg8::Gemm g{B16(WS_H), B16(WS_WD1T), DFFP, DFFP, T, DM}; pg8::StaticOrder S; S.init(T, DM, G, bid);
      const PEpiRes<0> e{0, ws}; pg8::gemm_phase(tid, RING, SCR, g, S, e); }
    GRID_BAR(); }
#pragma unroll 1
    for (int rep = 0; rep < REP3; ++rep) {
    { PHASE_IDS(); pg8::Gemm g{B16(WS_XB), B16(WS_WINT), DM, DM, T, NIN}; pg8::StaticOrder S; S.init(T, NIN, G, bid);
      const PEpiIn e{0, ws}; pg8::gemm_phase(tid, RING, SCR, g, S, e); }
    { PHASE_IDS(); pg8::Gemm g{B16(WS_MEMB), B16(WS_WXKVT), DM, DM, TM, DM}; pg8::StaticOrder S; S.init(TM, DM, G, (bid >= 64 && bid < 80) ? bid - 64 : -1); S.G = 16;
      const PEpiMemKV<false> e{0, ws}; pg8::gemm_phase(tid, RING, SCR, g, S, e); }
    { PHASE_IDS(); if (G > 80 && bid >= 80) for (int it = bid - 80; it < 8 * SG; it += G - 80) ssm_tables_item(it, tid, lds, ws);
      if (G <= 80) for (int it = bid; it < 8 * SG; it += G) ssm_tables_item(it, tid, lds, ws); }
    GRID_BAR(); }
#pragma unroll 1
    for (int rep = 0; rep < REP4; ++rep) {
    { PHASE_IDS(); pg8::Gemm g{B16(WS_CQ), B16(WS_WUQT), QRANK, QRANK, T, 1024}; pg8::StaticOrder S; S.init(T, 1024, G, bid);
      const PEpiQ e{0, ws}; pg8::gemm_phase(tid, RING, SCR, g, S, e); }
    { PHASE_IDS(); pg8::Gemm g{B16(WS_CKV), B16(WS_WUKVT), KVRANK, KVRANK, T, 1024}; pg8::StaticOrder S; S.init(T, 1024, G, bid);
      const PEpiKV<false> e{0, ws}; pg8::gemm_phase(tid, RING, SCR, g, S, e); }
    GRID_BAR(); }
#pragma unroll 1
    for (int rep = 0; rep < REP5; ++rep) {
    { PHASE_IDS(); const int vcu = (G % 8 == 0) ? (bid % 8) * (G / 8) + bid / 8 : bid;
#pragma unroll 1
      for (int rr = 0; rr < REP5A; ++rr)
      for (int v = vcu; v < 256; v += G) { const int bh = v >> 4, j = v & 15, b = bh / NH, h = bh % NH;
          const int wq = wave >> 1, qblk = (wq == 0) ? j : (wq == 1) ? 31 - j : (wq == 2) ? 63 - j : 32 + j;
          att::attn_wg<DQK, true>(tid, RING, B16(WS_Q) + (size_t)b * SEQ * (NH * DQK) + DQK * h, NH * DQK, B16(WS_K) + (size_t)b * SEQ * (NH * DQK) + DQK * h, NH * DQK, B16(WS_V) + (size_t)b * SEQ * 512 + DV * h, 512,
                                  B16(WS_YCAT) + (size_t)b * SEQ * DM + DV * h, DM, F32(WS_SSY) + (size_t)b * SEQ * 8 + h, 8, 64 * qblk + 32 * (wave & 1), qblk + 1, 64 - j); } }
    { PHASE_IDS(); const int vcu = (G % 8 == 0) ? (bid % 8) * (G / 8) + bid / 8 : bid;
#pragma unroll 1
      for (int rr = 0; rr < REP5S; ++rr)
      for (int v = vcu; v < 256; v += G) if ((v & 15) >= 8) ssm_unit((v >> 4) * 8 + (v & 15) - 8, tid, RING, ws); }
    GRID_BAR(); }
#pragma unroll 1
    for (int rep = 0; rep < REP6; ++rep) {
    { PHASE_IDS(); pg8::Gemm g{B16(WS_G), B16(WS_WGLUT), SSMW, SSMW, T, SSMW}; pg8::StaticOrder S; S.init(T, SSMW, G, bid);
      const PEpiGlu e{0, ws}; pg8::gemm_phase(tid, RING, SCR, g, S, e); }
    { PHASE_IDS(); const int nun = (T / 256) * (SSMW / 256);
      if (G > nun) { if (bid >= nun) convert_subset(WM_P6, (bid - nun) * NWAVES + wave, (G - nun) * NWAVES, lane, (LAS float*)(lds + wave * 8448), ws); }
      else convert_subset(WM_P6, bid * NWAVES + wave, G * NWAVES, lane, (LAS float*)(lds + wave * 8448), ws); }
    GRID_BAR(); }
#pragma unroll 1
    for (int rep = 0; rep < REP7; ++rep) {
    { PHASE_IDS(); pg8::Gemm g{B16(WS_YCAT), B16(WS_WOT), DM, DM, T, DM}; pg8::StaticOrder S; S.init(T, DM, G, bid);
      const PEpiWo e{8, ws}; pg8::gemm_phase(tid, RING, SCR, g, S, e); }
    GRID_BAR(); }
#pragma unroll 1
    for (int rep = 0; rep < REP8; ++rep) {
    { PHASE_IDS(); pg8::Gemm g{B16(WS_XB), B16(WS_WXQT), DM, DM, T, 512}; pg8::StaticOrder S; S.init(T, 512, G, bid);
      const PEpiXQ e{0, ws}; pg8::gemm_phase(tid, RING, SCR, g, S, e); }
    { PHASE_IDS(); const int nun = (T / 256) * (512 / 256);
      if (G > nun) { if (bid >= nun) convert_subset(WM_P8, (bid - nun) * NWAVES + wave, (G - nun) * NWAVES, lane, (LAS float*)(lds + wave * 8448), ws); }
      else convert_subset(WM_P8, bid * NWAVES + wave, G * NWAVES, lane, (LAS float*)(lds + wave * 8448), ws); }
    GRID_BAR(); }
#pragma unroll 1
    for (int rep = 0; rep < REP9; ++rep) {
    { PHASE_IDS(); const int vcu = (G % 8 == 0) ? (bid % 8) * (G / 8) + bid / 8 : bid;
      for (int v = vcu; v < 256; v += G) { const int bh = v >> 4, qb = v & 15, b = bh / NH, h = bh % NH; const size_t row0 = (size_t)b * SEQ + 256 * qb;
        att::attn_wg<128, false>(tid, RING, B16(WS_XQ) + (size_t)b * SEQ * 512 + 128 * h, 512, B16(WS_XK) + (size_t)b * MEML * 512 + 128 * h, 512, B16(WS_XV) + (size_t)b * MEML * 512 + 128 * h, 512,
                                 B16(WS_XO) + (size_t)b * SEQ * 512 + 128 * h, 512, (float*)nullptr, 0, 256 * qb + 32 * wave, MEML / 64, MEML / 64); } }
    GRID_BAR(); }
#pragma unroll 1
    for (int rep = 0; rep < REP10; ++rep) {
    { PHASE_IDS(); pg8::Gemm g{B16(WS_XO), B16(WS_WXOT), 512, 512, T, DM}; pg8::StaticOrder S; S.init(T, DM, G, bid);
      const PEpiRes<1> e{0, ws}; pg8::gemm_phase(tid, RING, SCR, g, S, e); }
    GRID_BAR(); }
#pragma unroll 1
    for (int rep = 0; rep < REP11; ++rep) {
    { PHASE_IDS(); pg8::Gemm g{B16(WS_XB), B16(WS_W2T), DM, DM, T, NUP}; pg8::StaticOrder S; S.init(T, NUP, G, bid);
      const PEpiUp<1> e{0, ws}; pg8::gemm_phase(tid, RING, SCR, g, S, e); }
    GRID_BAR(); }
    { PHASE_IDS(); pg8::Gemm g{B16(WS_H), B16(WS_WD2T), DFFP, DFFP, T, DM}; pg8::StaticOrder S; S.init(T, DM, G, bid);
      const PEpiRes<2> e{0, ws}; pg8::gemm_phase(tid, RING, SCR, g, S, e); }
}

extern "C" void kernel_launch(void* const* d_in, const int* in_sizes, int n_in, void* d_out, int out_size, void* d_ws, size_t ws_size, hipStream_t stream) {
    static int grid = 0;
    if (grid == 0) {
        if (n_in != 39 || out_size != T * DM || ws_size < WS_END) { fprintf(stderr, "kernel_launch: unexpected shapes (n_in %d out %d ws %zu)\n", n_in, out_size, ws_size); grid = -1; return; }
        int dev = 0, cus = 0, per_cu = 0;
        if (hipGetDevice(&dev) != hipSuccess || hipDeviceGetAttribute(&cus, hipDeviceAttributeMultiprocessorCount, dev) != hipSuccess) { grid = -1; return; }
        if (hipFuncSetAttribute((const void*)fwd_megakernel, hipFuncAttributeMaxDynamicSharedMemorySize, LDS_BYTES) != hipSuccess) { fprintf(stderr, "kernel_launch: hipFuncSetAttribute failed\n"); grid = -1; return; }
        if (hipOccupancyMaxActiveBlocksPerMultiprocessor(&per_cu, (const void*)fwd_megakernel, NTHREADS, LDS_BYTES) != hipSuccess || per_cu < 1) { fprintf(stderr, "kernel_launch: occupancy query says %d\n", per_cu); }
        (void)hipGetLastError();
        grid = cus;
    }
    if (grid < 0) return;
    (void)hipMemsetAsync((char*)d_ws + WS_CTL, 0, CTL_ZERO_BYTES, stream);
    Params p{};
    for (int i = 0; i < 39; ++i) p.in[i] = d_in[i];
    p.out = (float*)d_out; p.ws = (unsigned char*)d_ws;
    hipLaunchKernelGGL(fwd_megakernel, dim3(grid), dim3(NTHREADS), LDS_BYTES, stream, p);
}
```

Baseline: 1.066 ms.

## Split-KV causal attention with partner waves, swizzled K staging, and phase rebalancing

Replaces the MLA attention work-group body with a variant where short-causal waves finish their own query block, then take half the head-dim MMA work of a long partner block, and partial softmax states are merged through LDS. K tiles are staged with an XOR swizzle to reduce LDS bank conflicts, and the rope/K dimension reads are restructured. Weight conversion, memory-row conversion and rope table work move out of phase 0 into idle blocks during the first up-projection GEMM. The residual epilogue now reads the bf16 residual instead of the fp32 input, and thread ids are derived from lane counters. The change adds an LDS combine step and more code complexity in exchange for better load balance across waves.

Result: faster. 1.029 ms (-3.5%).

```diff
diff --git a/kernel.hip b/kernel.hip
--- a/kernel.hip
+++ b/kernel.hip
@@ -165,7 +165,8 @@
         const WDesc d = get_wdesc(ws, m); const int nt = 2 * wmat_tiles(m), nch = d.N / 32;
         for (int r = wrank; r < nt; r += nwaves) convert_item_wave(d, r % nch, r / nch, lane, scr); }
 }
-constexpr unsigned WM_P0 = (1u << 0) | (1u << 2) | (1u << 4) | (1u << 5) | (1u << 6) | (1u << 7) | (1u << 10);
+constexpr unsigned WM_P0 = (1u << 0);
+constexpr unsigned WM_P1 = (1u << 2) | (1u << 4) | (1u << 5) | (1u << 6) | (1u << 7) | (1u << 10);
 constexpr unsigned WM_P6 = (1u << 1) | (1u << 8) | (1u << 9);
 constexpr unsigned WM_P8 = (1u << 3) | (1u << 11);
 constexpr int NCONV_ITEMS = 2 * WTILES_TOTAL, NROW_ITEMS = T / 8, NMEM_ITEMS = TM / 8, NROPE_ITEMS = T * 32 / 512, NP0_ITEMS = NROW_ITEMS + NMEM_ITEMS + NROPE_ITEMS;
@@ -336,7 +337,7 @@
         EPI_FOR_AM { const int r = PROW(ai, m); float s = 0.f;
 #pragma unroll
             for (int bj = 0; bj < 2; ++bj) { const size_t off = (size_t)r * DM + 256 * u.pn + 128 * bj + 32 * wc + 8 * fq; f32x4 r0, r1;
-                if (MODE == 0) { const float* x = EFI(0); r0 = *(const f32x4*)(x + off); r1 = *(const f32x4*)(x + off + 4); } else unpack8(*(const u32x4*)(xb + off), r0, r1);
+                unpack8(*(const u32x4*)(xb + off), r0, r1);
                 const f32x4 v0 = r0 + acc[ai][bj][m][0] * alpha, v1 = r1 + acc[ai][bj][m][1] * alpha;
                 if (MODE == 2) { float* out = (float*)karg(39); *(f32x4*)(out + off) = v0; *(f32x4*)(out + off + 4) = v1; }
                 else { *(u32x4*)(xb + off) = pack8(v0, v1); s += dot4(v0) + dot4(v1); } }
@@ -608,11 +609,12 @@
 #pragma unroll
     for (int i = 0; i < C::NPW; ++i) { const int pi = wid * C::NPW + i;
         const bf16_t* src;
-        if (pi < C::NPK) src = Kg + (size_t)(64 * kt + lane) * ldk + 8 * pi;
+        if (pi < C::NPK) { const int seg = pi >> 3, kg = pi & 7, prow = lane >> 3, pch = lane & 7, kr = prow ^ (kg & 1), ch = pch ^ kr;
+            src = Kg + (size_t)(64 * kt + 8 * kg + kr) * ldk + 64 * seg + 8 * ch; }
         else { const unsigned pv = pi - C::NPK, row = 4 * pv + (lane >> 4), chs = lane & 15, ch = chs ^ (((row & 3u) << 2) | ((row >> 2) & 3u)); src = Vg + (size_t)(64 * kt + row) * ldv + 8 * ch; }
         __builtin_amdgcn_global_load_lds((const unsigned*)src, (LAS unsigned*)(stg + pi * 1024), 16, 0, 0); }
 }
-template <int DK, bool CAUSAL> __device__ __forceinline__ void attn_wg(int tid, LAS unsigned char* ring, const bf16_t* Qbh, int ldq, const bf16_t* Kbh, int ldk, const bf16_t* Vbh, int ldv, bf16_t* Obh, int ldo, float* ssout, int ssld, int qrow_w, int nt_w, int nt_max) {
+template <int DK, bool CAUSAL, int ABL = 0> __device__ __forceinline__ void attn_wg(int tid, LAS unsigned char* ring, const bf16_t* Qbh, int ldq, const bf16_t* Kbh, int ldk, const bf16_t* Vbh, int ldv, bf16_t* Obh, int ldo, float* ssout, int ssld, int qrow_w, int nt_w, int nt_max) {
     typedef Cfg<DK> C; constexpr float THR = 8.f;
     const int lane = tid & 63, wid = __builtin_amdgcn_readfirstlane(tid >> 6), c = lane & 31, hi = lane >> 5;
     stage_tile<DK>(ring, Kbh, ldk, Vbh, ldv, 0, wid, lane);
@@ -633,16 +635,21 @@
     f32x16 zero16;
 #pragma unroll
     for (int r = 0; r < 16; ++r) zero16[r] = 0.f;
+    const int kkr = c & 7, kkg = c >> 3; const unsigned kbase = (unsigned)(kkg * 1024 + (kkr ^ (kkg & 1)) * 128); unsigned koff[4];
+#pragma unroll
+    for (int i = 0; i < 4; ++i) koff[i] = (unsigned)(((2 * i + hi) ^ kkr) * 16);
     int st = 0;
     for (int t = 0; t < nt_max; ++t) {
         if (t + 1 < nt_max) asm volatile("s_waitcnt vmcnt(%0)" :: "n"(C::NPW) : "memory"); else asm volatile("s_waitcnt vmcnt(0)" ::: "memory");
         asm volatile("s_waitcnt lgkmcnt(0)" ::: "memory"); __builtin_amdgcn_s_barrier(); asm volatile("" ::: "memory");
-        if (t + 2 < nt_max) { const int st2 = (st == 0) ? 2 : st - 1; stage_tile<DK>(ring + st2 * C::STG, Kbh, ldk, Vbh, ldv, t + 2, wid, lane); }
+        if (t + 2 < nt_max && !((ABL & 8) && t > 0)) { const int st2 = (st == 0) ? 2 : st - 1; stage_tile<DK>(ring + st2 * C::STG, Kbh, ldk, Vbh, ldv, t + 2, wid, lane); }
         if (t < nt_w) {
             LAS unsigned char* stg = ring + st * C::STG;
             f32x16 p0, p1;
-            { const LAS unsigned char* kp = stg + hi * 1024 + c * 16; bf16x8 ka[4], kb[4];
-#define ATT_KLD(dst, s) do { dst[0] = *(const LAS bf16x8*)(kp + (s) * 2048); dst[1] = *(const LAS bf16x8*)(kp + (s) * 2048 + 512); dst[2] = *(const LAS bf16x8*)(kp + (s) * 2048 + 2048); dst[3] = *(const LAS bf16x8*)(kp + (s) * 2048 + 2560); } while (0)
+            if (ABL & 2) { p0 = zero16; p1 = zero16; asm volatile("" : "+v"(p0), "+v"(p1)); } else
+            { const LAS unsigned char* kp = stg + kbase; bf16x8 ka[4], kb[4];
+#define ATT_KA(s) (((s) >> 2) * 8192 + koff[(s) & 3])
+#define ATT_KLD(dst, s) do { dst[0] = *(const LAS bf16x8*)(kp + ATT_KA(s)); dst[1] = *(const LAS bf16x8*)(kp + ATT_KA(s) + 4096); dst[2] = *(const LAS bf16x8*)(kp + ATT_KA((s) + 1)); dst[3] = *(const LAS bf16x8*)(kp + ATT_KA((s) + 1) + 4096); } while (0)
 #define ATT_MM(k, s) do { p0 = __builtin_amdgcn_mfma_f32_32x32x16_bf16(k[0], qf[s], p0, 0, 0, 0); p1 = __builtin_amdgcn_mfma_f32_32x32x16_bf16(k[1], qf[s], p1, 0, 0, 0); \
                           p0 = __builtin_amdgcn_mfma_f32_32x32x16_bf16(k[2], qf[(s) + 1], p0, 0, 0, 0); p1 = __builtin_amdgcn_mfma_f32_32x32x16_bf16(k[3], qf[(s) + 1], p1, 0, 0, 0); } while (0)
 #define ATT_SB __builtin_amdgcn_sched_barrier(0)
@@ -668,8 +675,9 @@
 #pragma unroll
                     for (int r = 0; r < 16; ++r) o[d0][r] *= alpha; }
             float ps = 0.f;
-#pragma unroll
-            for (int r = 0; r < 16; ++r) { p0[r] = __builtin_amdgcn_exp2f(p0[r] - m); p1[r] = __builtin_amdgcn_exp2f(p1[r] - m); ps += p0[r] + p1[r]; }
+            if (!(ABL & 4)) {
+#pragma unroll
+            for (int r = 0; r < 16; ++r) { p0[r] = __builtin_amdgcn_exp2f(p0[r] - m); p1[r] = __builtin_amdgcn_exp2f(p1[r] - m); ps += p0[r] + p1[r]; } }
             l += ps;
             bf16x8 pf[4];
 #pragma unroll
@@ -683,7 +691,7 @@
                   dst[2 * ks + 1] = __builtin_amdgcn_ds_read_tr16_b64_v4i16((LAS v4i16_t*)(vt + vbase1 + 64u * ((unsigned)(d0) ^ q4) + 4096u * ks)); } } while (0)
 #define ATT_PV(v, d0) do { _Pragma("unroll") for (int ks = 0; ks < 4; ++ks) { const bf16x8 vf = {v[2 * ks][0], v[2 * ks][1], v[2 * ks][2], v[2 * ks][3], v[2 * ks + 1][0], v[2 * ks + 1][1], v[2 * ks + 1][2], v[2 * ks + 1][3]}; \
                   o[d0] = __builtin_amdgcn_mfma_f32_32x32x16_bf16(vf, pf[ks], o[d0], 0, 0, 0); } } while (0)
-              ATT_VLD(va, 0); ATT_SB; ATT_VLD(vb, 1); ATT_SB; ATT_PV(va, 0); ATT_SB; ATT_VLD(va, 2); ATT_SB; ATT_PV(vb, 1); ATT_SB; ATT_VLD(vb, 3); ATT_SB; ATT_PV(va, 2); ATT_SB; ATT_PV(vb, 3); ATT_SB;
+              if (!(ABL & 1)) { ATT_VLD(va, 0); ATT_SB; ATT_VLD(vb, 1); ATT_SB; ATT_PV(va, 0); ATT_SB; ATT_VLD(va, 2); ATT_SB; ATT_PV(vb, 1); ATT_SB; ATT_VLD(vb, 3); ATT_SB; ATT_PV(va, 2); ATT_SB; ATT_PV(vb, 3); ATT_SB; } else { asm volatile("" :: "v"(pf[0]), "v"(pf[1]), "v"(pf[2]), "v"(pf[3])); }
             }
         }
         st = (st == 2) ? 0 : st + 1;
@@ -695,6 +703,141 @@
 #pragma unroll
         for (int g = 0; g < 4; ++g) { f32x4 v = {o[d][4 * g] * il, o[d][4 * g + 1] * il, o[d][4 * g + 2] * il, o[d][4 * g + 3] * il}; ss += dot4(v); st_bf4(op + 32 * d + 8 * g + 4 * hi, v); }
     if (ssout) { ss += __shfl_xor(ss, 32); if (hi == 0) ssout[(size_t)(qrow_w + c) * ssld] = ss; }
+    asm volatile("s_waitcnt lgkmcnt(0)" ::: "memory"); __builtin_amdgcn_s_barrier(); asm volatile("" ::: "memory");
+}
+struct LaneC { unsigned kbase, koff[4], vbase0, vbase1, q4; int c, hi; };
+template <int DK, int MODE> __device__ __forceinline__ void tile_compute(const LAS unsigned char* stg, const bf16x8 (&qf)[8], const LAS unsigned char* qr, f32x16 (&o)[4], float& m, float& l, int t, int qrow_w, const LaneC& L) {
+    typedef Cfg<DK> C; constexpr float THR = 8.f; constexpr bool H0 = (MODE != 2), H1 = (MODE != 1);
+    const int qrow = qrow_w + L.c, hi = L.hi;
+    f32x16 p0 = {0.f, 0.f, 0.f, 0.f, 0.f, 0.f, 0.f, 0.f, 0.f, 0.f, 0.f, 0.f, 0.f, 0.f, 0.f, 0.f}, p1 = p0;
+    { const LAS unsigned char* kp = stg + L.kbase;
+#define ATT_KA(s) (((s) >> 2) * 8192 + L.koff[(s) & 3])
+#define ATT_SB __builtin_amdgcn_sched_barrier(0)
+      if (MODE == 0) { bf16x8 k3[3][2], q3[3];
+#define ATT_KLD(i, s) do { k3[i][0] = *(const LAS bf16x8*)(kp + ATT_KA(s)); k3[i][1] = *(const LAS bf16x8*)(kp + ATT_KA(s) + 4096); if ((s) >= 8) q3[i] = *(const LAS bf16x8*)(qr + ((s) - 8) * 32); } while (0)
+#define ATT_MM(i, s) do { const bf16x8 q_ = ((s) < 8) ? qf[(s) < 8 ? (s) : 0] : q3[i]; p0 = __builtin_amdgcn_mfma_f32_32x32x16_bf16(k3[i][0], q_, p0, 0, 0, 0); p1 = __builtin_amdgcn_mfma_f32_32x32x16_bf16(k3[i][1], q_, p1, 0, 0, 0); } while (0)
+          ATT_KLD(0, 0); ATT_KLD(1, 1); ATT_SB;
+#pragma unroll
+          for (int s = 0; s < DK / 16; ++s) { if (s + 2 < DK / 16) ATT_KLD((s + 2) % 3, s + 2); ATT_SB; ATT_MM(s % 3, s); ATT_SB; }
+#undef ATT_KLD
+#undef ATT_MM
+      } else { constexpr int KO = (MODE == 2) ? 4096 : 0; bf16x8 ka[4], kb[4];
+#define ATT_KLD1(dst, s) do { dst[0] = *(const LAS bf16x8*)(kp + ATT_KA(s) + KO); dst[1] = *(const LAS bf16x8*)(kp + ATT_KA((s) + 1) + KO); dst[2] = *(const LAS bf16x8*)(kp + ATT_KA((s) + 2) + KO); dst[3] = *(const LAS bf16x8*)(kp + ATT_KA((s) + 3) + KO); } while (0)
+#define ATT_MM1(k, s) do { _Pragma("unroll") for (int i_ = 0; i_ < 4; ++i_) { const bf16x8 q_ = ((s) < 8) ? qf[((s) < 8 ? (s) : 0) + i_] : *(const LAS bf16x8*)(qr + i_ * 32); if (MODE == 1) p0 = __builtin_amdgcn_mfma_f32_32x32x16_bf16(k[i_], q_, p0, 0, 0, 0); else p1 = __builtin_amdgcn_mfma_f32_32x32x16_bf16(k[i_], q_, p1, 0, 0, 0); } } while (0)
+          ATT_KLD1(ka, 0); ATT_SB; ATT_KLD1(kb, 4); ATT_SB; ATT_MM1(ka, 0); ATT_SB;
+          if (DK == 192) { ATT_KLD1(ka, 8); ATT_SB; ATT_MM1(kb, 4); ATT_SB; ATT_MM1(ka, 8); ATT_SB; } else { ATT_MM1(kb, 4); ATT_SB; }
+#undef ATT_KLD1
+#undef ATT_MM1
+      }
+    }
+    if (64 * t + 63 > qrow_w) {
+#pragma unroll
+        for (int r = 0; r < 16; ++r) { const int key = 64 * t + (r & 3) + 8 * (r >> 2) + 4 * hi; if (H0 && key > qrow) p0[r] = -INFINITY; if (H1 && key + 32 > qrow) p1[r] = -INFINITY; } }
+    float tm = H0 ? p0[0] : p1[0];
+#pragma unroll
+    for (int r = 0; r < 16; ++r) { if (H0) tm = fmaxf(tm, p0[r]); if (H1) tm = fmaxf(tm, p1[r]); }
+    { auto rr = __builtin_amdgcn_permlane32_swap(__float_as_uint(tm), __float_as_uint(tm), false, false); tm = fmaxf(__uint_as_float(rr[0]), __uint_as_float(rr[1])); }
+    if (__any(tm > m + THR)) {
+        const float mn = fmaxf(m, tm), alpha = __builtin_amdgcn_exp2f(m - mn); m = mn; l *= alpha;
+#pragma unroll
+        for (int d0 = 0; d0 < 4; ++d0)
+#pragma unroll
+            for (int r = 0; r < 16; ++r) o[d0][r] *= alpha; }
+    float ps = 0.f;
+#pragma unroll
+    for (int r = 0; r < 16; ++r) { if (H0) { p0[r] = __builtin_amdgcn_exp2f(p0[r] - m); ps += p0[r]; } if (H1) { p1[r] = __builtin_amdgcn_exp2f(p1[r] - m); ps += p1[r]; } }
+    l += ps;
+    bf16x8 pf[4];
+#pragma unroll
+    for (int ks = 0; ks < 4; ++ks) { u32x4 w = {0u, 0u, 0u, 0u};
+        if (ks < 2) { if (H0) { w.x = pk2(p0[8 * ks], p0[8 * ks + 1]); w.y = pk2(p0[8 * ks + 2], p0[8 * ks + 3]); w.z = pk2(p0[8 * ks + 4], p0[8 * ks + 5]); w.w = pk2(p0[8 * ks + 6], p0[8 * ks + 7]); } }
+        else if (H1) { const int b = 8 * (ks - 2); w.x = pk2(p1[b], p1[b + 1]); w.y = pk2(p1[b + 2], p1[b + 3]); w.z = pk2(p1[b + 4], p1[b + 5]); w.w = pk2(p1[b + 6], p1[b + 7]); }
+        pf[ks] = __builtin_bit_cast(bf16x8, w); }
+    { const LAS unsigned char* vt = stg + C::KB; constexpr int KS0 = H0 ? 0 : 2, NKS = (MODE == 0) ? 4 : 2; v4i16_t va[2 * NKS], vb[2 * NKS];
+#define ATT_VLD(dst, d0) do { _Pragma("unroll") for (int k_ = 0; k_ < NKS; ++k_) { \
+          dst[2 * k_] = __builtin_amdgcn_ds_read_tr16_b64_v4i16((LAS v4i16_t*)(vt + L.vbase0 + 64u * ((unsigned)(d0) ^ L.q4) + 4096u * (KS0 + k_))); \
+          dst[2 * k_ + 1] = __builtin_amdgcn_ds_read_tr16_b64_v4i16((LAS v4i16_t*)(vt + L.vbase1 + 64u * ((unsigned)(d0) ^ L.q4) + 4096u * (KS0 + k_))); } } while (0)
+#define ATT_PV(v, d0) do { _Pragma("unroll") for (int k_ = 0; k_ < NKS; ++k_) { const bf16x8 vf = {v[2 * k_][0], v[2 * k_][1], v[2 * k_][2], v[2 * k_][3], v[2 * k_ + 1][0], v[2 * k_ + 1][1], v[2 * k_ + 1][2], v[2 * k_ + 1][3]}; \
+          o[d0] = __builtin_amdgcn_mfma_f32_32x32x16_bf16(vf, pf[KS0 + k_], o[d0], 0, 0, 0); } } while (0)
+      ATT_VLD(va, 0); ATT_SB; ATT_VLD(vb, 1); ATT_SB; ATT_PV(va, 0); ATT_SB; ATT_VLD(va, 2); ATT_SB; ATT_PV(vb, 1); ATT_SB; ATT_VLD(vb, 3); ATT_SB; ATT_PV(va, 2); ATT_SB; ATT_PV(vb, 3); ATT_SB;
+#undef ATT_VLD
+#undef ATT_PV
+    }
+#undef ATT_KA
+#undef ATT_SB
+}
+__device__ __forceinline__ void attn_store(const f32x16 (&o)[4], float l, bf16_t* Obh, int ldo, float* ssout, int ssld, int qrow_w, int c, int hi) {
+    l += __shfl_xor(l, 32); const float il = 1.f / l; float ss = 0.f;
+    bf16_t* op = Obh + (size_t)(qrow_w + c) * ldo;
+#pragma unroll
+    for (int d = 0; d < 4; ++d)
+#pragma unroll
+        for (int g = 0; g < 4; ++g) { f32x4 v = {o[d][4 * g] * il, o[d][4 * g + 1] * il, o[d][4 * g + 2] * il, o[d][4 * g + 3] * il}; ss += dot4(v); st_bf4(op + 32 * d + 8 * g + 4 * hi, v); }
+    if (ssout) { ss += __shfl_xor(ss, 32); if (hi == 0) ssout[(size_t)(qrow_w + c) * ssld] = ss; }
+}
+template <int DK> __device__ __forceinline__ void attn_wg2(int tid, LAS unsigned char* ring, LAS float* comb, unsigned char* ws, int b, int h, int qrow_own, int nt_own, int qrow_par, int nt_par, int nt_max) {
+    typedef Cfg<DK> C;
+    constexpr int ldq = NH * DQK, ldk = NH * DQK, ldv = 512, ldo = DM, ssld = 8;
+    const bf16_t* Qbh = EB16(WS_Q) + (size_t)b * SEQ * ldq + DQK * h; const bf16_t* Kbh = EB16(WS_K) + (size_t)b * SEQ * ldk + DQK * h; const bf16_t* Vbh = EB16(WS_V) + (size_t)b * SEQ * ldv + DV * h;
+    bf16_t* Obh = EB16(WS_YCAT) + (size_t)b * SEQ * ldo + DV * h; float* ssout = EF32(WS_SSY) + (size_t)b * SEQ * ssld + h;
+    const int lane = tid & 63, wid = __builtin_amdgcn_readfirstlane(tid >> 6), c = lane & 31, hi = lane >> 5;
+    const bool is_short = nt_own < nt_par;
+    stage_tile<DK>(ring, Kbh, ldk, Vbh, ldv, 0, wid, lane);
+    if (nt_max > 1) stage_tile<DK>(ring + C::STG, Kbh, ldk, Vbh, ldv, 1, wid, lane);
+    static_assert(DK == 192, "attn_wg2 is the MLA body");
+    LAS unsigned char* qslot = ring + 3 * C::STG + wid * 4608; const LAS unsigned char* qr = qslot + c * 144 + hi * 16;
+    bf16x8 qf[8];
+#define ATT_LOADQ(qrow_) do { const bf16_t* qp = Qbh + (size_t)((qrow_) + c) * ldq + 8 * hi; bf16x8 qrp[4]; \
+      _Pragma("unroll") for (int s = 0; s < 8; ++s) qf[s] = *(const bf16x8*)(qp + 16 * s); \
+      _Pragma("unroll") for (int s = 0; s < 4; ++s) qrp[s] = *(const bf16x8*)(qp + 128 + 16 * s); \
+      _Pragma("unroll") for (int s = 0; s < 4; ++s) *(LAS bf16x8*)(qslot + c * 144 + hi * 16 + s * 32) = qrp[s]; \
+      asm volatile("s_waitcnt lgkmcnt(0)" ::: "memory"); } while (0)
+    ATT_LOADQ(qrow_own);
+    f32x16 o[4];
+#pragma unroll
+    for (int r = 0; r < 16; ++r) { o[0][r] = 0.f; o[1][r] = 0.f; o[2][r] = 0.f; o[3][r] = 0.f; }
+    float m = -1e30f, l = 0.f;
+    LaneC LC; { const unsigned q4 = (lane & 15) >> 2, p4 = lane & 3, blk = (lane >> 4) & 1, cl = 2 * blk + (p4 >> 1); LC.q4 = q4; LC.c = c; LC.hi = hi;
+        LC.vbase0 = 256u * (4 * hi + q4) + 16u * (cl ^ (unsigned)hi) + 8u * (p4 & 1); LC.vbase1 = 2048u + 256u * (4 * hi + q4) + 16u * (cl ^ (2u + (unsigned)hi)) + 8u * (p4 & 1);
+        const int kkr = c & 7, kkg = c >> 3; LC.kbase = (unsigned)(kkg * 1024 + (kkr ^ (kkg & 1)) * 128);
+#pragma unroll
+        for (int i = 0; i < 4; ++i) LC.koff[i] = (unsigned)(((2 * i + hi) ^ kkr) * 16); }
+    const int nt_sw = is_short ? nt_own : nt_par;
+    int st = 0;
+#define ATT_ITER_HEAD() do { if (t + 1 < nt_max) asm volatile("s_waitcnt vmcnt(%0)" :: "n"(C::NPW) : "memory"); else asm volatile("s_waitcnt vmcnt(0)" ::: "memory"); \
+        asm volatile("s_waitcnt lgkmcnt(0)" ::: "memory"); __builtin_amdgcn_s_barrier(); asm volatile("" ::: "memory"); \
+        if (t + 2 < nt_max) { const int st2 = (st == 0) ? 2 : st - 1; stage_tile<DK>(ring + st2 * C::STG, Kbh, ldk, Vbh, ldv, t + 2, wid, lane); } } while (0)
+    int t = 0;
+#pragma unroll 1
+    for (; t < nt_sw; ++t) { ATT_ITER_HEAD(); tile_compute<DK, 0>(ring + st * C::STG, qf, qr, o, m, l, t, qrow_own, LC); st = (st == 2) ? 0 : st + 1; }
+    int qrow_cur = qrow_own, nt_end = nt_own;
+    if (is_short) {
+        attn_store(o, l, Obh, ldo, ssout, ssld, qrow_own, c, hi);
+        ATT_LOADQ(qrow_par);
+#pragma unroll
+        for (int r = 0; r < 16; ++r) { o[0][r] = 0.f; o[1][r] = 0.f; o[2][r] = 0.f; o[3][r] = 0.f; }
+        m = -1e30f; l = 0.f; qrow_cur = qrow_par; nt_end = nt_par; }
+#pragma unroll 1
+    for (; t < nt_max; ++t) { ATT_ITER_HEAD();
+        if (t < nt_end) { if (is_short) tile_compute<DK, 2>(ring + st * C::STG, qf, qr, o, m, l, t, qrow_cur, LC); else tile_compute<DK, 1>(ring + st * C::STG, qf, qr, o, m, l, t, qrow_cur, LC); }
+        st = (st == 2) ? 0 : st + 1; }
+#undef ATT_ITER_HEAD
+    asm volatile("s_waitcnt lgkmcnt(0)" ::: "memory"); __builtin_amdgcn_s_barrier(); asm volatile("" ::: "memory");
+    LAS float* slot = comb + ((wid & 3) * 64 + lane) * 68;
+    if (is_short) { slot[0] = m; slot[1] = l;
+#pragma unroll
+        for (int d = 0; d < 4; ++d)
+#pragma unroll
+            for (int g = 0; g < 4; ++g) *(LAS f32x4*)(slot + 4 + 16 * d + 4 * g) = (f32x4){o[d][4 * g], o[d][4 * g + 1], o[d][4 * g + 2], o[d][4 * g + 3]}; }
+    asm volatile("s_waitcnt lgkmcnt(0)" ::: "memory"); __builtin_amdgcn_s_barrier(); asm volatile("" ::: "memory");
+    if (!is_short) { const float mh = slot[0], lh = slot[1]; const float ms = fmaxf(m, mh), ao = __builtin_amdgcn_exp2f(m - ms), ah = __builtin_amdgcn_exp2f(mh - ms); l = l * ao + lh * ah;
+#pragma unroll
+        for (int d = 0; d < 4; ++d)
+#pragma unroll
+            for (int g = 0; g < 4; ++g) { const f32x4 v = *(const LAS f32x4*)(slot + 4 + 16 * d + 4 * g);
+#pragma unroll
+                for (int i = 0; i < 4; ++i) o[d][4 * g + i] = o[d][4 * g + i] * ao + v[i] * ah; }
+        attn_store(o, l, Obh, ldo, ssout, ssld, qrow_own, c, hi); }
     asm volatile("s_waitcnt lgkmcnt(0)" ::: "memory"); __builtin_amdgcn_s_barrier(); asm volatile("" ::: "memory");
 }
 }
@@ -824,7 +967,7 @@
 }
 
 constexpr int NWAVES = 8, NTHREADS = NWAVES * 64;
-constexpr int RING_BYTES = 131072, LDSCTL_OFF = RING_BYTES, MISC_OFF = LDSCTL_OFF + 320, SCR_OFF = RING_BYTES + 1024, LDS_BYTES = 163840;
+constexpr int RING_BYTES = 131072, LDS_BYTES = 163840, LDSCTL_OFF = LDS_BYTES - 1024, MISC_OFF = LDSCTL_OFF + 320, SCR_OFF = RING_BYTES + 1024;
 constexpr size_t CTL_ZERO_BYTES = 64 * 1024;
 constexpr int CW_BAR = 1024;
 #define RLX_AGENT __ATOMIC_RELAXED, __HIP_MEMORY_SCOPE_AGENT
@@ -842,10 +985,11 @@
 __device__ __forceinline__ unsigned xb_xcc_id() { return (unsigned)__builtin_amdgcn_s_getreg((3 << 11) | 20) & 0xFu; }
 #define XB_SPIN(cond, bar) do { unsigned _sp = 0; while (cond) { __builtin_amdgcn_s_sleep(1); \
     if ((++_sp & 255u) == 0u) { if (xb_ld(&(bar)[XB_TMO])) break; if (_sp > XB_SPIN_CAP) { atomicAdd(&(bar)[XB_TMO], 1u); break; } } } } while (0)
-struct XcdBarrier { unsigned* bar; unsigned x; volatile LAS unsigned* st; };
-__device__ __forceinline__ XcdBarrier xcd_barrier_post(unsigned* bar, volatile LAS unsigned* st) {
-    XcdBarrier b; b.bar = bar; b.x = xb_xcc_id(); b.st = st;
-    if (threadIdx.x == 0) (void)xb_add(&bar[XB_XCNT(b.x)], 1u);
+__device__ __forceinline__ int hw_lane() { return (int)__builtin_amdgcn_mbcnt_hi(~0u, __builtin_amdgcn_mbcnt_lo(~0u, 0u)); }
+struct XcdBarrier { unsigned* bar; unsigned x; volatile LAS unsigned* st; int wave; };
+__device__ __forceinline__ XcdBarrier xcd_barrier_post(unsigned* bar, volatile LAS unsigned* st, int wave) {
+    XcdBarrier b; b.bar = bar; b.x = xb_xcc_id(); b.st = st; b.wave = wave;
+    if (wave == 0 && hw_lane() == 0) (void)xb_add(&bar[XB_XCNT(b.x)], 1u);
     return b;
 }
 __device__ __forceinline__ void xcd_barrier_complete(unsigned* bar, unsigned x, unsigned& nloc, unsigned& nx) {
@@ -864,7 +1008,7 @@
 __device__ __forceinline__ void xcd_barrier(const XcdBarrier& b) {
     asm volatile("s_waitcnt vmcnt(0)" ::: "memory");
     __syncthreads();
-    if (threadIdx.x == 0) {
+    if (b.wave == 0 && hw_lane() == 0) {
         unsigned* bar = b.bar;
         __builtin_amdgcn_s_waitcnt(0);
         unsigned nloc = b.st[0], nx = b.st[1];
@@ -890,22 +1034,23 @@
     __syncthreads();
 }
 
-constexpr int REP5A = 1, REP5S = 1; constexpr int REP0 = 1; constexpr int REP1 = 1; constexpr int REP2 = 1; constexpr int REP3 = 1; constexpr int REP4 = 1; constexpr int REP5 = 1; constexpr int REP6 = 1; constexpr int REP7 = 1; constexpr int REP8 = 1; constexpr int REP9 = 1; constexpr int REP10 = 1; constexpr int REP11 = 1;
+constexpr int REP5A = 1, REP5S = 1, ATT_ABL = 0; constexpr int REP0 = 1; constexpr int REP1 = 1; constexpr int REP2 = 1; constexpr int REP3 = 1; constexpr int REP4 = 1; constexpr int REP5 = 1; constexpr int REP6 = 1; constexpr int REP7 = 1; constexpr int REP8 = 1; constexpr int REP9 = 1; constexpr int REP10 = 1; constexpr int REP11 = 1;
 #define FI(i) ((const float*)karg(i))
 #define KOUT() ((float*)karg(39))
 #define KWS() ((unsigned char*)karg(40))
 #define B16(off) ((bf16_t*)(ws + (off)))
 #define F32(off) ((float*)(ws + (off)))
-#define PHASE_IDS() int tid = threadIdx.x; asm volatile("" : "+v"(tid)); const int lane = tid & 63, wave = __builtin_amdgcn_readfirstlane(tid >> 6), half = tid >> 8, vtid = tid & 255; \
+#define PHASE_IDS() int tid = wave_idx * 64 + hw_lane(); asm volatile("" : "+v"(tid)); const int lane = tid & 63, wave = __builtin_amdgcn_readfirstlane(tid >> 6), half = tid >> 8, vtid = tid & 255; \
     const int G = gridDim.x, bid = blockIdx.x; unsigned char* ws = KWS(); (void)lane; (void)wave; (void)half; (void)vtid; (void)G; (void)bid; (void)ws
 #define FOR_VB(vb, n) for (int vb = 2 * bid + half; vb < (n); vb += 2 * G)
 #define RING ((LAS unsigned char*)lds)
 #define SCR ((LAS float*)(lds + SCR_OFF))
 __global__ void __launch_bounds__(NTHREADS, 2) fwd_megakernel(Params P) {
     extern __shared__ __attribute__((aligned(16))) unsigned char lds[];
-    { const int tid0 = threadIdx.x; for (int u = tid0; u < (LDS_BYTES - LDSCTL_OFF) / 4; u += NTHREADS) ((unsigned*)(lds + LDSCTL_OFF))[u] = 0u; }
+    const int wave_idx = __builtin_amdgcn_readfirstlane((int)threadIdx.x >> 6);
+    { const int tid0 = wave_idx * 64 + hw_lane(); for (int u = tid0; u < (LDS_BYTES - LDSCTL_OFF) / 4; u += NTHREADS) ((unsigned*)(lds + LDSCTL_OFF))[u] = 0u; }
     __syncthreads();
-    XcdBarrier bar = xcd_barrier_post((unsigned*)(KWS() + WS_CTL) + CW_BAR, (volatile LAS unsigned*)(lds + MISC_OFF) + 8);
+    XcdBarrier bar = xcd_barrier_post((unsigned*)(KWS() + WS_CTL) + CW_BAR, (volatile LAS unsigned*)(lds + MISC_OFF) + 8, wave_idx);
 #define GRID_BAR() xcd_barrier(bar)
 
 #pragma unroll 1
@@ -913,21 +1058,22 @@
     { PHASE_IDS();
         LAS float* scr = (LAS float*)(lds + wave * 8448);
         convert_subset(WM_P0, bid * NWAVES + wave, G * NWAVES, lane, scr, ws);
-        for (int idx = bid * NWAVES + wave; idx < NP0_ITEMS; idx += G * NWAVES) {
-            if (idx < NROW_ITEMS) { const int r0 = 8 * idx; const float* x = FI(0);
+        for (int idx = bid * NWAVES + wave; idx < NROW_ITEMS; idx += G * NWAVES) { const int r0 = 8 * idx; const float* x = FI(0);
 #pragma unroll 2
-                for (int j = 0; j < 8; ++j) row_to_bf16(x, B16(WS_XB), F32(WS_SS), r0 + j, lane); }
-            else if (idx < NROW_ITEMS + NMEM_ITEMS) { const int r0 = 8 * (idx - NROW_ITEMS); const float* mem = FI(1);
-                for (int j = 0; j < 8; ++j) row_to_bf16(mem, B16(WS_MEMB), F32(WS_SSMEM), r0 + j, lane); }
-            else { const int e0 = 512 * (idx - NROW_ITEMS - NMEM_ITEMS); const int* pos = (const int*)karg(2);
-                for (int j = 0; j < 8; ++j) rope_entry(pos, (float2*)(ws + WS_ROPE), e0 + 64 * j + lane); }
-        }
+            for (int j = 0; j < 8; ++j) row_to_bf16(x, B16(WS_XB), F32(WS_SS), r0 + j, lane); }
     }
     GRID_BAR(); }
 #pragma unroll 1
     for (int rep = 0; rep < REP1; ++rep) {
     { PHASE_IDS(); pg8::Gemm g{B16(WS_XB), B16(WS_W1T), DM, DM, T, NUP}; pg8::StaticOrder S; S.init(T, NUP, G, bid);
       const PEpiUp<1> e{0, ws}; pg8::gemm_phase(tid, RING, SCR, g, S, e); }
+    { PHASE_IDS(); const int nfull = ((T / 256) * (NUP / 256)) % G;
+      const int nw = (nfull > 0 ? (G - nfull) : G) * NWAVES, wr = ((nfull > 0 ? bid - nfull : bid)) * NWAVES + wave;
+      if (nfull == 0 || bid >= nfull) { LAS float* scr = (LAS float*)(lds + wave * 8448);
+          convert_subset(WM_P1, wr, nw, lane, scr, ws);
+          for (int idx = wr; idx < NMEM_ITEMS + NROPE_ITEMS; idx += nw) {
+              if (idx < NMEM_ITEMS) { const int r0 = 8 * idx; const float* mem = FI(1); for (int j = 0; j < 8; ++j) row_to_bf16(mem, B16(WS_MEMB), F32(WS_SSMEM), r0 + j, lane); }
+              else { const int e0 = 512 * (idx - NMEM_ITEMS); const int* pos = (const int*)karg(2); for (int j = 0; j < 8; ++j) rope_entry(pos, (float2*)(ws + WS_ROPE), e0 + 64 * j + lane); } } } }
     GRID_BAR(); }
 #pragma unroll 1
     for (int rep = 0; rep < REP2; ++rep) {
@@ -956,9 +1102,8 @@
 #pragma unroll 1
       for (int rr = 0; rr < REP5A; ++rr)
       for (int v = vcu; v < 256; v += G) { const int bh = v >> 4, j = v & 15, b = bh / NH, h = bh % NH;
-          const int wq = wave >> 1, qblk = (wq == 0) ? j : (wq == 1) ? 31 - j : (wq == 2) ? 63 - j : 32 + j;
-          att::attn_wg<DQK, true>(tid, RING, B16(WS_Q) + (size_t)b * SEQ * (NH * DQK) + DQK * h, NH * DQK, B16(WS_K) + (size_t)b * SEQ * (NH * DQK) + DQK * h, NH * DQK, B16(WS_V) + (size_t)b * SEQ * 512 + DV * h, 512,
-                                  B16(WS_YCAT) + (size_t)b * SEQ * DM + DV * h, DM, F32(WS_SSY) + (size_t)b * SEQ * 8 + h, 8, 64 * qblk + 32 * (wave & 1), qblk + 1, 64 - j); } }
+          const int wq = wave >> 1, qblk = (wq == 0) ? j : (wq == 1) ? 31 - j : (wq == 2) ? 63 - j : 32 + j, qpar = (wq == 0) ? 63 - j : (wq == 1) ? 32 + j : (wq == 2) ? j : 31 - j;
+          att::attn_wg2<DQK>(tid, RING, (LAS float*)RING, ws, b, h, 64 * qblk + 32 * (wave & 1), qblk + 1, 64 * qpar + 32 * (wave & 1), qpar + 1, 64 - j); } }
     { PHASE_IDS(); const int vcu = (G % 8 == 0) ? (bid % 8) * (G / 8) + bid / 8 : bid;
 #pragma unroll 1
       for (int rr = 0; rr < REP5S; ++rr)
```
